# Kernel optimization log

Measured on AMD Instinct MI355X. Metric: run time of the kernel, lower is better.

Reference implementation:

```python
"""Two-layer bidirectional hybrid encoder trunk (interleaved token mixers).

Layer i uses token mixer (i mod 2):
  mixer 0: windowed grouped-query attention (+-128 tokens), learned per-head sink logit,
           rotary positions, computed over banded 128-query blocks;
  mixer 1: short gated convolution y = W_out(B * conv3(C * (W_in x))), centred width-3 depthwise conv.
Every layer is followed by a gated MLP whose gate branch passes through a centred depthwise
width-3 convolution over positions before SiLU. Sandwich RMSNorm around every sub-layer.

Inputs:  x (BATCH, SEQ, D_MODEL) float32, positions (SEQ,) int32, plus parameters.
Output:  (BATCH, SEQ, D_MODEL).
"""
import math
import jax, jax.numpy as jnp
from jax import lax

D_MODEL = 1024
BATCH = 16
SEQ = 2048
DEPTH = 2

N_MIXERS = 2
N_HEADS = 16
N_KV_HEADS = 4
HEAD_DIM = 64
GROUP = N_HEADS // N_KV_HEADS
Q_DIM = N_HEADS * HEAD_DIM
KV_DIM = N_KV_HEADS * HEAD_DIM
QKV_DIM = Q_DIM + 2 * KV_DIM
WINDOW = 128
BLOCK = 128
ROPE_THETA = 10000.0
CONV_WIDTH = 3
CONV_DIM = D_MODEL
D_FF = 2816
RMS_EPS = 1e-6
NEG_INF = -1e30
N_ATTN_LAYERS = (DEPTH + 1) // 2
N_CONV_LAYERS = DEPTH // 2


def _rmsnorm(x, g):
    xf = x.astype(jnp.float32)
    y = xf * lax.rsqrt(jnp.mean(xf * xf, axis=-1, keepdims=True) + RMS_EPS)
    return (y * g.astype(jnp.float32)).astype(x.dtype)


def _dwconv3(x, w):
    xp = jnp.pad(x, ((0, 0), (1, 1), (0, 0)))
    return xp[:, :-2] * w[0] + xp[:, 1:-1] * w[1] + xp[:, 2:] * w[2]


def _rope_tables(positions, dtype):
    inv_freq = ROPE_THETA ** (-jnp.arange(0, HEAD_DIM, 2, dtype=jnp.float32) / HEAD_DIM)
    ang = positions.astype(jnp.float32)[:, None] * inv_freq[None, :]
    ang = jnp.concatenate([ang, ang], axis=-1)
    return jnp.cos(ang).astype(dtype), jnp.sin(ang).astype(dtype)


def _rotate_half(x):
    x1, x2 = jnp.split(x, 2, axis=-1)
    return jnp.concatenate([-x2, x1], axis=-1)


def _windowed_gqa(h, w_qkv, sink, w_o, cos, sin):
    B, S, _ = h.shape
    nb = S // BLOCK
    qkv = h @ w_qkv
    q = qkv[..., :Q_DIM].reshape(B, S, N_KV_HEADS, GROUP, HEAD_DIM)
    k = qkv[..., Q_DIM:Q_DIM + KV_DIM].reshape(B, S, N_KV_HEADS, HEAD_DIM)
    v = qkv[..., Q_DIM + KV_DIM:].reshape(B, S, N_KV_HEADS, HEAD_DIM)
    cq, sq = cos[None, :, None, None, :], sin[None, :, None, None, :]
    ck, sk = cos[None, :, None, :], sin[None, :, None, :]
    q = q * cq + _rotate_half(q) * sq
    k = k * ck + _rotate_half(k) * sk

    q_blk = q.reshape(B, nb, BLOCK, N_KV_HEADS, GROUP, HEAD_DIM).transpose(1, 0, 2, 3, 4, 5)

    def band(t):
        tp = jnp.pad(t, ((0, 0), (BLOCK, BLOCK), (0, 0), (0, 0)))
        tp = tp.reshape(B, nb + 2, BLOCK, N_KV_HEADS, HEAD_DIM)
        win = jnp.concatenate([tp[:, 0:nb], tp[:, 1:nb + 1], tp[:, 2:nb + 2]], axis=2)
        return win.transpose(1, 0, 2, 3, 4)

    k_win, v_win = band(k), band(v)
    r = jnp.arange(BLOCK)[:, None]
    t = jnp.arange(3 * BLOCK)[None, :]
    in_band = jnp.abs(t - BLOCK - r) <= WINDOW
    sink_f = sink.astype(jnp.float32).reshape(N_KV_HEADS, GROUP)[None, :, :, None, None]
    scale = 1.0 / math.sqrt(HEAD_DIM)

    def one_block(args):
        blk, qb, kb, vb = args
        k_pos = blk * BLOCK - BLOCK + t
        valid = in_band & (k_pos >= 0) & (k_pos < S)
        s = jnp.einsum('bqngd,bknd->bngqk', qb, kb).astype(jnp.float32) * scale
        s = jnp.where(valid[None, None, None], s, NEG_INF)
        m = jnp.maximum(jnp.max(s, axis=-1, keepdims=True), sink_f)
        p = jnp.exp(s - m)
        denom = jnp.sum(p, axis=-1, keepdims=True) + jnp.exp(sink_f - m)
        p = (p / denom).astype(vb.dtype)
        return jnp.einsum('bngqk,bknd->bqngd', p, vb)

    o = lax.map(one_block, (jnp.arange(nb), q_blk, k_win, v_win))
    o = o.transpose(1, 0, 2, 3, 4, 5).reshape(B, S, Q_DIM)
    return o @ w_o


def _short_conv_mixer(h, w_in, conv_w, w_out):
    bcx = h @ w_in
    b_gate, c_gate, xv = jnp.split(bcx, 3, axis=-1)
    y = b_gate * _dwconv3(c_gate * xv, conv_w)
    return y @ w_out


def _conv_glu_ffn(h, w_gate_up, conv_w, w_down):
    gu = h @ w_gate_up
    g, u = jnp.split(gu, 2, axis=-1)
    return (jax.nn.silu(_dwconv3(g, conv_w)) * u) @ w_down


def setup_inputs(seed: int = 0) -> dict:
    key = jax.random.key(seed)
    ks = jax.random.split(key, 12)
    f32 = jnp.float32

    def dense(k, shape, fan_in):
        return jax.random.normal(k, shape, f32) * fan_in ** -0.5

    return {
        "x": jax.random.normal(ks[0], (BATCH, SEQ, D_MODEL), f32),
        "positions": jnp.arange(SEQ, dtype=jnp.int32),
        "attn_w_qkv": dense(ks[1], (N_ATTN_LAYERS, D_MODEL, QKV_DIM), D_MODEL),
        "attn_sink": 0.5 * jax.random.normal(ks[2], (N_ATTN_LAYERS, N_HEADS), f32),
        "attn_w_o": dense(ks[3], (N_ATTN_LAYERS, Q_DIM, D_MODEL), Q_DIM),
        "conv_w_in": dense(ks[4], (N_CONV_LAYERS, D_MODEL, 3 * CONV_DIM), D_MODEL),
        "conv_w": dense(ks[5], (N_CONV_LAYERS, CONV_WIDTH, CONV_DIM), CONV_WIDTH),
        "conv_w_out": dense(ks[6], (N_CONV_LAYERS, CONV_DIM, D_MODEL), CONV_DIM),
        "norm_gains": 1.0 + 0.05 * jax.random.normal(ks[7], (DEPTH, 4, D_MODEL), f32),
        "ffn_w_gate_up": dense(ks[8], (DEPTH, D_MODEL, 2 * D_FF), D_MODEL),
        "ffn_conv_w": dense(ks[9], (DEPTH, CONV_WIDTH, D_FF), CONV_WIDTH),
        "ffn_w_down": dense(ks[10], (DEPTH, D_FF, D_MODEL), D_FF),
    }


def reference(x, positions, attn_w_qkv, attn_sink, attn_w_o, conv_w_in, conv_w, conv_w_out,
              norm_gains, ffn_w_gate_up, ffn_conv_w, ffn_w_down):
    cos, sin = _rope_tables(positions, x.dtype)
    h = x
    for i in range(DEPTH):
        g_pre_mix, g_post_mix, g_pre_ffn, g_post_ffn = (norm_gains[i, j] for j in range(4))
        hn = _rmsnorm(h, g_pre_mix)
        if i % N_MIXERS == 0:
            a = i // N_MIXERS
            mix = _windowed_gqa(hn, attn_w_qkv[a], attn_sink[a], attn_w_o[a], cos, sin)
        else:
            c = i // N_MIXERS
            mix = _short_conv_mixer(hn, conv_w_in[c], conv_w[c], conv_w_out[c])
        h = h + _rmsnorm(mix, g_post_mix)
        f = _conv_glu_ffn(_rmsnorm(h, g_pre_ffn), ffn_w_gate_up[i], ffn_conv_w[i], ffn_w_down[i])
        h = h + _rmsnorm(f, g_post_ffn)
    return h
```

## Files before the change

kernel.hip:

```cpp
#include <hip/hip_runtime.h>
#include <hip/hip_cooperative_groups.h>
#include <cstdio>
#include <cstdint>
namespace cg = cooperative_groups;
namespace pg8 {
#define PG8_LAS __attribute__((address_space(3)))
typedef unsigned short bf16_t;
typedef short bf16x8 __attribute__((ext_vector_type(8)));
typedef float f32x4 __attribute__((ext_vector_type(4)));
typedef unsigned u32x4 __attribute__((ext_vector_type(4)));
constexpr int BM = 256, BK = 64, HALF = 128, HTB = HALF * BK * 2  , STAGE_BYTES = 8 * HTB, NXCD = 8, WGM = 8;

__host__ __device__ __forceinline__ int lds_byte(int r, int c) { const int st = (r >> 4) * 2 + (c >> 5), rr = r & 15, cc = c & 31, ob = rr * 64 + cc * 2; return st * 1024 + (ob ^ (((ob >> 9) & 1) << 5)); }
__host__ __device__ __forceinline__ void stage_rc(int b, int& R, int& C) { const int st = b / 1024, sb = b % 1024, swz = sb ^ (((sb >> 9) & 1) << 5); R = (st >> 1) * 16 + swz / 64; C = (st & 1) * 32 + (swz % 64) / 2; }
__host__ __device__ __forceinline__ int perm32(int rho) { const int n = rho >> 4, i = rho & 15; return 8 * (i >> 2) + 4 * n + (i & 3); }

typedef unsigned u32x2 __attribute__((ext_vector_type(2)));
struct Unit { int pm, pn, w; };
struct Gemm { const bf16_t* A; const bf16_t* Bt; int M, N, K; const bf16_t* A2; const bf16_t* Bt2; };

struct StaticOrder {
    int nM, nN, nwg, G, c, n2;
    __host__ __device__ void init(int M, int N, int G_, int c_, int n2_ = 0) { nM = M / BM; nN = N / BM; nwg = nM * nN; G = G_; c = c_; n2 = n2_; }
    __host__ __device__ bool next(int i, Unit& u) const {
        const long L = (long)i * G + c; if (L >= nwg + n2) return false;
        if (L >= nwg) { u.w = 1; u.pm = 0; u.pn = (int)(L - nwg); return true; }
        u.w = 0;
        int wgid = (int)L; { const int q = nwg / NXCD, r = nwg % NXCD, xcd = wgid % NXCD, off = wgid / NXCD; wgid = (xcd < r ? xcd * (q + 1) : r * (q + 1) + (xcd - r) * q) + off; }
        const int nig = WGM * nN, gid = wgid / nig, fm = gid * WGM, gsz = (nM - fm) < WGM ? (nM - fm) : WGM;
        u.pm = fm + ((wgid % nig) % gsz); u.pn = (wgid % nig) / gsz; return true;
    }
    __device__ __forceinline__ void a_ready(const Unit&) const {}
    __device__ __forceinline__ void done(const Unit&) const {}
};

__device__ __forceinline__ unsigned cvt_pk_bf16(float lo, float hi) { unsigned r; asm volatile("v_cvt_pk_bf16_f32 %0, %1, %2" : "=v"(r) : "v"(lo), "v"(hi)); return r; }
__device__ __forceinline__ u32x4 pack8(const f32x4 a, const f32x4 b) { u32x4 w; w.x = cvt_pk_bf16(a[0], a[1]); w.y = cvt_pk_bf16(a[2], a[3]); w.z = cvt_pk_bf16(b[0], b[1]); w.w = cvt_pk_bf16(b[2], b[3]); return w; }
__device__ __forceinline__ f32x4 bf_lo4(const u32x4 w) { return (f32x4){__uint_as_float(w.x << 16), __uint_as_float(w.x & 0xffff0000u), __uint_as_float(w.y << 16), __uint_as_float(w.y & 0xffff0000u)}; }
__device__ __forceinline__ f32x4 bf_hi4(const u32x4 w) { return (f32x4){__uint_as_float(w.z << 16), __uint_as_float(w.z & 0xffff0000u), __uint_as_float(w.w << 16), __uint_as_float(w.w & 0xffff0000u)}; }

struct EpiStore {
    static constexpr bool PERM = true, AFTER_DRAIN = false;
    bf16_t* O; int ldc;
    __device__ __forceinline__ void operator()(const f32x4 (&acc)[2][2][4][2], const Unit& u, int wr, int wc, int fr, int fq) const {
        const int row0 = u.pm * BM + wr * 64 + fr, col0 = u.pn * BM + wc * 32 + 8 * fq;
#pragma unroll
        for (int ai = 0; ai < 2; ++ai)
#pragma unroll
            for (int m = 0; m < 4; ++m) { bf16_t* rowp = O + (size_t)(row0 + ai * HALF + m * 16) * ldc + col0;
#pragma unroll
                for (int bj = 0; bj < 2; ++bj) *(u32x4*)(rowp + bj * HALF) = pack8(acc[ai][bj][m][0], acc[ai][bj][m][1]); }
    }
};

struct EpiQKV {
    static constexpr bool PERM = true, AFTER_DRAIN = false;
    bf16_t* Q; long offK, offV; const float* rcos; const float* rsin; float qscale; int mtok;
    __device__ __forceinline__ void operator()(const f32x4 (&acc)[2][2][4][2], const Unit& u, int wr, int wc, int fr, int fq) const {
        const bool isv = u.w != 0, isq = u.pn < 4;
        bf16_t* base = Q + (isv ? offV : (isq ? 0L : offK)); const int ldc = isv ? mtok : (isq ? 1024 : 256), colt = (isv || isq) ? u.pn * BM : 0; const float sc = (!isv && isq) ? qscale : 1.0f;
        const int i0 = 4 * ((wc & 1) * 4 + fq);
#pragma unroll
        for (int ai = 0; ai < 2; ++ai)
#pragma unroll
            for (int m = 0; m < 4; ++m) {
                const int row = u.pm * BM + ai * HALF + wr * 64 + m * 16 + fr, s = row & 2047;
                f32x4 c = (f32x4){1.f, 1.f, 1.f, 1.f}, sn = (f32x4){0.f, 0.f, 0.f, 0.f};
                if (!isv) { c = *(const f32x4*)(rcos + s * 32 + i0) * sc; sn = *(const f32x4*)(rsin + s * 32 + i0) * sc; }
                bf16_t* rowp = base + (size_t)row * ldc + colt + wc * 32 + 8 * fq;
#pragma unroll
                for (int bj = 0; bj < 2; ++bj) { const f32x4 x1 = acc[ai][bj][m][0], x2 = acc[ai][bj][m][1];
                    *(u32x4*)(rowp + bj * HALF) = pack8(x1 * c - x2 * sn, x2 * c + x1 * sn); }
                if (m & 1) asm volatile("" ::: "memory");
            }
    }
};

struct EpiCX {
    static constexpr bool PERM = true, AFTER_DRAIN = false;
    bf16_t* P;
    __device__ __forceinline__ void operator()(const f32x4 (&acc)[2][2][4][2], const Unit& u, int wr, int wc, int fr, int fq) const {
        const int row0 = u.pm * BM + wr * 64 + fr, col0 = u.pn * HALF + wc * 32 + 8 * fq;
#pragma unroll
        for (int ai = 0; ai < 2; ++ai)
#pragma unroll
            for (int m = 0; m < 4; ++m)
                *(u32x4*)(P + (size_t)(row0 + ai * HALF + m * 16) * 1024 + col0) = pack8(acc[ai][0][m][0] * acc[ai][1][m][0], acc[ai][0][m][1] * acc[ai][1][m][1]);
    }
};

template <int MODE> struct EpiConv {
    static constexpr bool PERM = true, AFTER_DRAIN = false;
    const bf16_t* G; const float* cw; bf16_t* O; int ldc;
    __device__ __forceinline__ void operator()(const f32x4 (&acc)[2][2][4][2], const Unit& u, int wr, int wc, int fr, int fq) const {
        const int row0 = u.pm * BM + wr * 64 + fr;
#pragma unroll
        for (int bj = 0; bj < 2; ++bj) {
            const int col = u.pn * BM + bj * HALF + wc * 32 + 8 * fq;
            const f32x4 w0a = *(const f32x4*)(cw + col), w0b = *(const f32x4*)(cw + col + 4);
            const f32x4 w1a = *(const f32x4*)(cw + ldc + col), w1b = *(const f32x4*)(cw + ldc + col + 4);
            const f32x4 w2a = *(const f32x4*)(cw + 2 * ldc + col), w2b = *(const f32x4*)(cw + 2 * ldc + col + 4);
#pragma unroll
            for (int ai = 0; ai < 2; ++ai)
#pragma unroll
                for (int m = 0; m < 4; ++m) {
                    const int row = row0 + ai * HALF + m * 16, s = row & 2047;
                    const bf16_t* gp = G + (size_t)row * ldc + col;
                    const u32x4 zc = *(const u32x4*)gp;
                    u32x4 zp = (u32x4){0u, 0u, 0u, 0u}, zn = (u32x4){0u, 0u, 0u, 0u};
                    if (s > 0) zp = *(const u32x4*)(gp - ldc);
                    if (s < 2047) zn = *(const u32x4*)(gp + ldc);
                    f32x4 za = w0a * bf_lo4(zp) + w1a * bf_lo4(zc) + w2a * bf_lo4(zn);
                    f32x4 zb = w0b * bf_hi4(zp) + w1b * bf_hi4(zc) + w2b * bf_hi4(zn);
                    f32x4 oa, ob;
                    if (MODE == 0) { oa = acc[ai][bj][m][0] * za; ob = acc[ai][bj][m][1] * zb; }
                    else {
#pragma unroll
                        for (int e = 0; e < 4; ++e) {
                            oa[e] = za[e] * __builtin_amdgcn_rcpf(1.0f + __builtin_amdgcn_exp2f(za[e] * -1.4426950408889634f)) * acc[ai][bj][m][0][e];
                            ob[e] = zb[e] * __builtin_amdgcn_rcpf(1.0f + __builtin_amdgcn_exp2f(zb[e] * -1.4426950408889634f)) * acc[ai][bj][m][1][e]; }
                    }
                    *(u32x4*)(O + (size_t)row * ldc + col) = pack8(oa, ob);
                    if (m & 1) asm volatile("" ::: "memory");
                }
        }
    }
};

__device__ __forceinline__ float dpp_shr1(float oldv, float src) { return __int_as_float(__builtin_amdgcn_update_dpp(__float_as_int(oldv), __float_as_int(src), 0x111, 0xf, 0xf, false)); }
__device__ __forceinline__ float dpp_shl1(float oldv, float src) { return __int_as_float(__builtin_amdgcn_update_dpp(__float_as_int(oldv), __float_as_int(src), 0x101, 0xf, 0xf, false)); }
__device__ __forceinline__ float dpp_ror1(float src) { return __int_as_float(__builtin_amdgcn_update_dpp(0, __float_as_int(src), 0x121, 0xf, 0xf, false)); }
__device__ __forceinline__ float dpp_ror15(float src) { return __int_as_float(__builtin_amdgcn_update_dpp(0, __float_as_int(src), 0x12F, 0xf, 0xf, false)); }
struct EpiGU {
    static constexpr bool PERM = true, AFTER_DRAIN = false;
    const bf16_t* GH; const float* cw; bf16_t* ACT; PG8_LAS unsigned char* xlds; int ff;
    __device__ __forceinline__ void operator()(const f32x4 (&acc)[2][2][4][2], const Unit& u, int wr, int wc, int fr, int fq) const {
        const int colg = 32 * wc + 8 * fq, ch0 = u.pn * HALF + colg, pmod = u.pm & 7;
        f32x4 w0[2], w1[2], w2[2];
#pragma unroll
        for (int n = 0; n < 2; ++n) { w0[n] = *(const f32x4*)(cw + ch0 + 4 * n); w1[n] = *(const f32x4*)(cw + ff + ch0 + 4 * n); w2[n] = *(const f32x4*)(cw + 2 * ff + ch0 + 4 * n); }
        f32x4 top[2], bot[2];
#pragma unroll
        for (int n = 0; n < 2; ++n) { top[n] = (f32x4){0.f, 0.f, 0.f, 0.f}; bot[n] = (f32x4){0.f, 0.f, 0.f, 0.f}; }
        if (wr == 0 && fr == 0 && pmod != 0) { const u32x4 v = *(const u32x4*)(GH + (size_t)(2 * u.pm) * (2 * ff) + u.pn * BM + colg); top[0] = bf_lo4(v); top[1] = bf_hi4(v); }
        if (wr == 1 && fr == 15 && pmod != 7) { const u32x4 v = *(const u32x4*)(GH + (size_t)(2 * (u.pm + 1) + 1) * (2 * ff) + u.pn * BM + colg); bot[0] = bf_lo4(v); bot[1] = bf_hi4(v); }
        PG8_LAS float* XF = (PG8_LAS float*)xlds; PG8_LAS float* XL = XF + 4 * HALF;
        if (fr == 0) {
#pragma unroll
            for (int ai = 0; ai < 2; ++ai)
#pragma unroll
                for (int n = 0; n < 2; ++n) *(PG8_LAS f32x4*)(XF + (2 * ai + wr) * HALF + colg + 4 * n) = acc[ai][0][0][n];
        }
        if (fr == 15) {
#pragma unroll
            for (int ai = 0; ai < 2; ++ai)
#pragma unroll
                for (int n = 0; n < 2; ++n) *(PG8_LAS f32x4*)(XL + (2 * ai + wr) * HALF + colg + 4 * n) = acc[ai][0][3][n];
        }
        asm volatile("s_waitcnt lgkmcnt(0)" ::: "memory"); __builtin_amdgcn_s_barrier(); asm volatile("" ::: "memory");
#pragma unroll
        for (int ai = 0; ai < 2; ++ai) {
            const int k = 2 * ai + wr;
            f32x4 pr[2], nx[2];
#pragma unroll
            for (int n = 0; n < 2; ++n) {
                pr[n] = (k == 0) ? top[n] : *(const PG8_LAS f32x4*)(XL + (k - 1) * HALF + colg + 4 * n);
                nx[n] = (k == 3) ? bot[n] : *(const PG8_LAS f32x4*)(XF + ((k + 1) & 3) * HALF + colg + 4 * n);
            }
#pragma unroll
            for (int m = 0; m < 4; ++m) {
                f32x4 o[2];
#pragma unroll
                for (int n = 0; n < 2; ++n)
#pragma unroll
                    for (int e = 0; e < 4; ++e) {
                        const float g = acc[ai][0][m][n][e];
                        const float oldp = (m == 0) ? pr[n][e] : dpp_ror1(acc[ai][0][m > 0 ? m - 1 : 0][n][e]);
                        const float oldn = (m == 3) ? nx[n][e] : dpp_ror15(acc[ai][0][m < 3 ? m + 1 : 3][n][e]);
                        const float P = dpp_shr1(oldp, g), N = dpp_shl1(oldn, g);
                        const float z = w0[n][e] * P + w1[n][e] * g + w2[n][e] * N;
                        o[n][e] = z * __builtin_amdgcn_rcpf(1.0f + __builtin_amdgcn_exp2f(z * -1.4426950408889634f)) * acc[ai][1][m][n][e];
                    }
                *(u32x4*)(ACT + (size_t)(u.pm * BM + ai * HALF + wr * 64 + m * 16 + fr) * ff + ch0) = pack8(o[0], o[1]);
            }
        }
    }
};

template <class Epi, class Sched, bool ALIGN_EPI = false, bool SP2 = false>
__device__ __forceinline__ void gemm_phase(PG8_LAS unsigned char* lds, const Gemm g, const Sched& S, const Epi& E) {
    int tid_ = threadIdx.x; asm volatile("" : "+v"(tid_));
    const int tid = tid_, wid = __builtin_amdgcn_readfirstlane(tid >> 6), lane = tid & 63, wr = wid >> 2, wc = wid & 3, fr = lane & 15, fq = lane >> 4;
    const int K = g.K, nt = K / BK;
    unsigned voffA[2], voffB[2];
#pragma unroll
    for (int i = 0; i < 2; ++i) { int R, C; stage_rc(tid * 16 + i * 8192, R, C); const int Rb = Epi::PERM ? ((R & ~31) + perm32(R & 31)) : R;
        voffA[i] = (unsigned)(R * K + C) * 2u; voffB[i] = (unsigned)(Rb * K + C) * 2u; }
    const size_t kstep = (size_t)(BK * 2);
    const size_t hstep = (size_t)HALF * K * 2;
    const size_t tstep = 2 * hstep;
    const unsigned ldsw = (unsigned)wid * 1024u;
    const int aoff = lds_byte(wr * 64 + fr, fq * 8), boff = lds_byte(wc * 32 + fr, fq * 8);
#define PG8_SA(b, h) (((b) * 2 + (h)) * HTB)
#define PG8_SB(b, h) ((4 + (b) * 2 + (h)) * HTB)
#define PG8_STAGE(bufoff, gbase, voff) do { _Pragma("unroll") for (int _i = 0; _i < 2; ++_i) \
        __builtin_amdgcn_global_load_lds((const unsigned*)((const char*)(gbase) + (voff)[_i]), (PG8_LAS unsigned*)(lds + (bufoff) + ldsw + _i * 8192), 16, 0, 0); } while (0)
#define PG8_LDA(dst, b, h) do { _Pragma("unroll") for (int m = 0; m < 4; ++m) _Pragma("unroll") for (int k = 0; k < 2; ++k) dst[m][k] = *(const PG8_LAS bf16x8*)(lds + PG8_SA(b, h) + aoff + m * 2048 + k * 1024); } while (0)
#define PG8_LDB(dst, b, h) do { _Pragma("unroll") for (int n = 0; n < 2; ++n) _Pragma("unroll") for (int k = 0; k < 2; ++k) dst[n][k] = *(const PG8_LAS bf16x8*)(lds + PG8_SB(b, h) + boff + n * 2048 + k * 1024); } while (0)
#define PG8_MMA(ai, bj, At, Bt) do { __builtin_amdgcn_s_setprio(1); _Pragma("unroll") for (int m = 0; m < 4; ++m) _Pragma("unroll") for (int n = 0; n < 2; ++n) _Pragma("unroll") for (int k = 0; k < 2; ++k) \
        acc[ai][bj][m][n] = __builtin_amdgcn_mfma_f32_16x16x32_bf16(Bt[n][k], At[m][k], acc[ai][bj][m][n], 0, 0, 0); __builtin_amdgcn_s_setprio(0); } while (0)
#define PG8_WAIT_V(n) asm volatile("s_waitcnt vmcnt(" #n ")" ::: "memory")
#define PG8_WAIT_L(n) asm volatile("s_waitcnt lgkmcnt(" #n ")" ::: "memory")
#define PG8_BAR __builtin_amdgcn_s_barrier()
#define PG8_SCHED __builtin_amdgcn_sched_barrier(0)
    Unit cur, nxt; int ui = 0;
    if (!S.next(0, cur)) return;
    f32x4 acc[2][2][4][2];
#pragma unroll
    for (int a = 0; a < 2; ++a)
#pragma unroll
        for (int b = 0; b < 2; ++b)
#pragma unroll
            for (int m = 0; m < 4; ++m)
#pragma unroll
                for (int n = 0; n < 2; ++n) acc[a][b][m][n] = (f32x4){0.f, 0.f, 0.f, 0.f};
    bf16x8 At[4][2], B0[2][2], B1[2][2];
    const char* cA = (const char*)(cur.w ? g.A2 : g.A) + (size_t)cur.pm * tstep; const char* cB = (const char*)(cur.w ? g.Bt2 : g.Bt) + (size_t)cur.pn * tstep;
    S.a_ready(cur);
    if constexpr (SP2) {
        PG8_STAGE(PG8_SB(0, 0), cB, voffB); PG8_STAGE(PG8_SB(0, 1), cB + hstep, voffB); PG8_STAGE(PG8_SA(0, 0), cA, voffA); PG8_STAGE(PG8_SA(0, 1), cA + hstep, voffA);
        if (wr == 1) PG8_BAR;
        PG8_WAIT_V(2); PG8_BAR;
        PG8_STAGE(PG8_SB(1, 0), cB + kstep, voffB); PG8_STAGE(PG8_SA(1, 0), cA + kstep, voffA); PG8_STAGE(PG8_SB(1, 1), cB + hstep + kstep, voffB);
        PG8_WAIT_V(6); PG8_BAR;
    } else {
        PG8_STAGE(PG8_SB(0, 0), cB, voffB); PG8_STAGE(PG8_SA(0, 0), cA, voffA); PG8_STAGE(PG8_SB(0, 1), cB + hstep, voffB); PG8_STAGE(PG8_SA(0, 1), cA + hstep, voffA);
        if (wr == 1) PG8_BAR;
        PG8_WAIT_V(4); PG8_BAR;
        PG8_STAGE(PG8_SB(1, 0), cB + kstep, voffB); PG8_STAGE(PG8_SA(1, 0), cA + kstep, voffA); PG8_STAGE(PG8_SB(1, 1), cB + hstep + kstep, voffB);
        PG8_WAIT_V(6); PG8_BAR;
    }
    for (;;) {
        const bool has_next = S.next(ui + 1, nxt);
        const char* nA = has_next ? (const char*)(nxt.w ? g.A2 : g.A) + (size_t)nxt.pm * tstep : cA; const char* nB = has_next ? (const char*)(nxt.w ? g.Bt2 : g.Bt) + (size_t)nxt.pn * tstep : cB;
        for (int t = 0; t < nt; t += 2) {
            const bool last = (t == nt - 2);
            const char* a1 = cA + (size_t)(t + 1) * kstep;
            const char* a2 = last ? nA : cA + (size_t)(t + 2) * kstep; const char* b2 = last ? nB : cB + (size_t)(t + 2) * kstep;
            const char* a3 = a2 + kstep; const char* b3 = b2 + kstep;
            if (last && has_next) S.a_ready(nxt);
            if constexpr (SP2) {
            PG8_LDB(B0, 0, 0); PG8_LDB(B1, 0, 1); PG8_SCHED; PG8_LDA(At, 0, 0); PG8_STAGE(PG8_SA(1, 1), a1 + hstep, voffA);
            PG8_WAIT_V(8); PG8_WAIT_L(0); PG8_BAR; PG8_MMA(0, 0, At, B0); PG8_MMA(0, 1, At, B1); PG8_BAR; PG8_SCHED;
            PG8_LDA(At, 0, 1); PG8_STAGE(PG8_SB(0, 0), b2, voffB); PG8_STAGE(PG8_SB(0, 1), b2 + hstep, voffB); PG8_STAGE(PG8_SA(0, 0), a2, voffA);
            PG8_WAIT_V(8); PG8_WAIT_L(0); PG8_BAR; PG8_MMA(1, 0, At, B0); PG8_MMA(1, 1, At, B1); PG8_BAR; PG8_SCHED;
            PG8_LDB(B0, 1, 0); PG8_LDB(B1, 1, 1); PG8_SCHED; PG8_LDA(At, 1, 0); PG8_STAGE(PG8_SA(0, 1), a2 + hstep, voffA);
            PG8_WAIT_V(8); PG8_WAIT_L(0); PG8_BAR; PG8_MMA(0, 0, At, B0); PG8_MMA(0, 1, At, B1); PG8_BAR; PG8_SCHED;
            PG8_LDA(At, 1, 1); PG8_STAGE(PG8_SB(1, 0), b3, voffB); PG8_STAGE(PG8_SB(1, 1), b3 + hstep, voffB); PG8_STAGE(PG8_SA(1, 0), a3, voffA);
            PG8_WAIT_V(8); PG8_WAIT_L(0); PG8_BAR; PG8_MMA(1, 0, At, B0); PG8_MMA(1, 1, At, B1); PG8_BAR; PG8_SCHED;
            } else {
            PG8_LDB(B0, 0, 0); PG8_SCHED; PG8_LDA(At, 0, 0); PG8_STAGE(PG8_SA(1, 1), a1 + hstep, voffA);
            PG8_WAIT_L(8); PG8_BAR; PG8_WAIT_L(0); PG8_MMA(0, 0, At, B0); PG8_BAR; PG8_SCHED;
            PG8_LDB(B1, 0, 1); PG8_STAGE(PG8_SB(0, 0), b2, voffB);
            PG8_BAR; PG8_WAIT_L(0); PG8_MMA(0, 1, At, B1); PG8_BAR;
            PG8_LDA(At, 0, 1); PG8_STAGE(PG8_SA(0, 0), a2, voffA);
            PG8_BAR; PG8_WAIT_L(0); PG8_MMA(1, 0, At, B0); PG8_BAR; PG8_SCHED;
            PG8_STAGE(PG8_SB(0, 1), b2 + hstep, voffB);
            PG8_WAIT_V(6); PG8_BAR; PG8_MMA(1, 1, At, B1); PG8_BAR;
            PG8_LDB(B0, 1, 0); PG8_SCHED; PG8_LDA(At, 1, 0); PG8_STAGE(PG8_SA(0, 1), a2 + hstep, voffA);
            PG8_WAIT_L(8); PG8_BAR; PG8_WAIT_L(0); PG8_MMA(0, 0, At, B0); PG8_BAR; PG8_SCHED;
            PG8_LDB(B1, 1, 1); PG8_STAGE(PG8_SB(1, 0), b3, voffB);
            PG8_BAR; PG8_WAIT_L(0); PG8_MMA(0, 1, At, B1); PG8_BAR;
            PG8_LDA(At, 1, 1); PG8_STAGE(PG8_SA(1, 0), a3, voffA);
            PG8_BAR; PG8_WAIT_L(0); PG8_MMA(1, 0, At, B0); PG8_BAR; PG8_SCHED;
            PG8_STAGE(PG8_SB(1, 1), b3 + hstep, voffB);
            PG8_WAIT_V(6); PG8_BAR; PG8_MMA(1, 1, At, B1); PG8_BAR;
            }
        }
        if constexpr (ALIGN_EPI) { if (wr == 0) PG8_BAR; }
        if constexpr (!Epi::AFTER_DRAIN) { E(acc, cur, wr, wc, fr, fq); S.done(cur); }
        if (!has_next) break;
#pragma unroll
        for (int a = 0; a < 2; ++a)
#pragma unroll
            for (int b = 0; b < 2; ++b)
#pragma unroll
                for (int m = 0; m < 4; ++m)
#pragma unroll
                    for (int n = 0; n < 2; ++n) acc[a][b][m][n] = (f32x4){0.f, 0.f, 0.f, 0.f};
        cur = nxt; cA = nA; cB = nB; ++ui;
        if constexpr (ALIGN_EPI) { if (wr == 1) PG8_BAR; }
    }
    PG8_WAIT_V(0);
    if constexpr (!ALIGN_EPI) { if (wr == 0) PG8_BAR; }
    PG8_BAR;
    if constexpr (Epi::AFTER_DRAIN) { E.fused(acc, cur, wr, wc, fr, fq, lds, wid, lane); S.done(cur); }
#undef PG8_SA
#undef PG8_SB
#undef PG8_STAGE
#undef PG8_LDA
#undef PG8_LDB
#undef PG8_MMA
#undef PG8_WAIT_V
#undef PG8_WAIT_L
#undef PG8_BAR
#undef PG8_SCHED
}
}

constexpr int BATCH = 16, SEQ = 2048, DM = 1024, MTOK = BATCH * SEQ, NQKV = 1536, FF = 2816, NH = 16, NKV = 4, HD = 64;
constexpr float RMS_EPS = 1e-6f, LOG2E = 1.4426950408889634f;
constexpr int NWAVES = 8;
#define LAS __attribute__((address_space(3)))
typedef unsigned short bf16;
typedef float f32x4 __attribute__((ext_vector_type(4)));
typedef float f32x16 __attribute__((ext_vector_type(16)));
typedef unsigned u32x4 __attribute__((ext_vector_type(4)));
typedef unsigned u32x2 __attribute__((ext_vector_type(2)));
typedef short bf16x8 __attribute__((ext_vector_type(8)));

constexpr size_t MiB = 1u << 20;
constexpr size_t WS_WQKV = 0, WS_WO = 3 * MiB, WS_WIN = 5 * MiB, WS_WOUT = 11 * MiB, WS_WGU = 13 * MiB  , WS_WD = 35 * MiB  ;
constexpr size_t WS_ROPE = 46 * MiB;
constexpr size_t WS_CTL = 46 * MiB + 768 * 1024;
constexpr size_t WS_XNB = 47 * MiB;
constexpr size_t WS_GH = 48 * MiB;
constexpr size_t WS_XN = 52 * MiB;
constexpr size_t WS_Y = 116 * MiB;
constexpr size_t WS_ACT = 180 * MiB;
constexpr size_t WS_Q = 180 * MiB, WS_K = 244 * MiB, WS_VT = 260 * MiB;
constexpr size_t WS_P = 180 * MiB, WS_Y2 = 244 * MiB;
constexpr size_t WS_END = 356 * MiB;

constexpr int LDS_BYTES = 147456, LDS_BARST = 131072 + 64, LDS_XCH = 131072 + 1024;
constexpr int BAR_WORDS = 3456;

__device__ __forceinline__ unsigned f2bf(float f) { unsigned u = __builtin_bit_cast(unsigned, f); return (u + 0x7fffu + ((u >> 16) & 1u)) >> 16; }
__device__ __forceinline__ unsigned pk2(float lo, float hi) { return f2bf(lo) | (f2bf(hi) << 16); }
__device__ __forceinline__ float wave_sum(float v) {
#pragma unroll
    for (int o = 1; o < 64; o <<= 1) v += __shfl_xor(v, o);
    return v;
}

#define RLX_AGENT __ATOMIC_RELAXED, __HIP_MEMORY_SCOPE_AGENT
#define XB_TMO      128
#define XB_XCNT(j)  (256  + 64 * (j))
#define XB_XSUB(j)  (1280 + 64 * (j))
#define XB_XGEN(j)  (2304 + 64 * (j))
#define XB_TOP      3328
#define XB_TOPGEN   3392
#define XCD_BAR_WORDS 3456
#define XB_SPIN_CAP (1u << 18)

__device__ __forceinline__ unsigned xb_ld(unsigned* p)              { return __hip_atomic_load(p, __ATOMIC_RELAXED, __HIP_MEMORY_SCOPE_AGENT); }
__device__ __forceinline__ unsigned xb_add(unsigned* p, unsigned v) { return __hip_atomic_fetch_add(p, v, __ATOMIC_RELAXED, __HIP_MEMORY_SCOPE_AGENT); }
__device__ __forceinline__ unsigned xb_xcc_id() { return (unsigned)__builtin_amdgcn_s_getreg((3 << 11) | 20) & 0xFu; }
#define XB_SPIN(cond, bar) do { unsigned _sp = 0; while (cond) { __builtin_amdgcn_s_sleep(1); \
    if ((++_sp & 255u) == 0u) { if (xb_ld(&(bar)[XB_TMO])) break; if (_sp > XB_SPIN_CAP) { atomicAdd(&(bar)[XB_TMO], 1u); break; } } } } while (0)

struct XcdBarrier {
    unsigned* bar; unsigned x;
    volatile LAS unsigned* st;
};

__device__ __forceinline__ XcdBarrier xcd_barrier_post(unsigned* bar, volatile LAS unsigned* st) {
    XcdBarrier b; b.bar = bar; b.x = xb_xcc_id(); b.st = st;
    if (threadIdx.x == 0) (void)xb_add(&bar[XB_XCNT(b.x)], 1u);
    return b;
}
__device__ __forceinline__ void xcd_barrier_complete(unsigned* bar, unsigned x, unsigned& nloc, unsigned& nx) {
    const unsigned G = gridDim.x * gridDim.y * gridDim.z;
    unsigned sum, cnt, mine, sp = 0u;
    for (;;) {
        sum = 0u; cnt = 0u; mine = 0u;
#pragma unroll
        for (unsigned j = 0; j < 16; ++j) { const unsigned c = xb_ld(&bar[XB_XCNT(j)]); sum += c; cnt += (c > 0u) ? 1u : 0u; mine = (j == x) ? c : mine; }
        if (sum == G) break;
        __builtin_amdgcn_s_sleep(1);
        if ((++sp & 255u) == 0u) { if (xb_ld(&bar[XB_TMO])) break; if (sp > XB_SPIN_CAP) { atomicAdd(&bar[XB_TMO], 1u); break; } }
    }
    nloc = mine > 0u ? mine : 1u; nx = cnt > 0u ? cnt : 1u;
}

__device__ __forceinline__ void xcd_barrier(const XcdBarrier& b) {
    asm volatile("s_waitcnt vmcnt(0)" ::: "memory");
    __syncthreads();
    if (threadIdx.x == 0) {
        unsigned* bar = b.bar;
        __builtin_amdgcn_s_waitcnt(0);
        unsigned nloc = b.st[0], nx = b.st[1];
        if (nloc == 0u) { xcd_barrier_complete(bar, b.x, nloc, nx); b.st[0] = nloc; b.st[1] = nx; }
        const unsigned old = xb_add(&bar[XB_XSUB(b.x)], 1u);
        const unsigned gen = old / nloc;
        if (old + 1u == (gen + 1u) * nloc) {
            __builtin_amdgcn_fence(__ATOMIC_RELEASE, "agent");
            asm volatile("s_waitcnt vmcnt(0)" ::: "memory");
            const unsigned og = xb_add(&bar[XB_TOP], 1u);
            const unsigned tg = og / nx;
            if (og + 1u == (tg + 1u) * nx) xb_add(&bar[XB_TOPGEN], 1u);
            else XB_SPIN(xb_ld(&bar[XB_TOPGEN]) == tg, bar);
            __builtin_amdgcn_fence(__ATOMIC_ACQUIRE, "agent");
            xb_add(&bar[XB_XGEN(b.x)], 1u);
            asm volatile("s_waitcnt vmcnt(0)" ::: "memory");
        } else {
            XB_SPIN(xb_ld(&bar[XB_XGEN(b.x)]) == gen, bar);
            __builtin_amdgcn_fence(__ATOMIC_ACQUIRE, "agent");
            asm volatile("s_waitcnt vmcnt(0)" ::: "memory");
        }
    }
    __syncthreads();
}

namespace att {
constexpr int KSTR = 144, VSTR = 776, LDS_K = 0, LDS_V = 384 * KSTR;
__device__ __forceinline__ int crow(int r, int hi) { return (r & 3) + 8 * (r >> 2) + 4 * hi; }
#define MFMA32(a, b, c) __builtin_amdgcn_mfma_f32_32x32x16_bf16((a), (b), (c), 0, 0, 0)
__device__ __forceinline__ void attn_phase(LAS unsigned char* lds, bf16* Q, const bf16* Kg, const bf16* Vt, const float* sink) {
    int tid_ = threadIdx.x; asm volatile("" : "+v"(tid_));
    const int tid = tid_, lane = tid & 63, wid = __builtin_amdgcn_readfirstlane(tid >> 6), i32 = lane & 31, hi = lane >> 5;
    for (int u = blockIdx.x; u < BATCH * 16 * NKV; u += gridDim.x) {
        const int kvh = u & 3, blk = (u >> 2) & 15, b = u >> 6;
        const int tlo = blk == 0 ? 128 : 0, thi = blk == 15 ? 256 : 384;
        const long tok0 = (long)b * SEQ + blk * 128 - 128;
#pragma unroll
        for (int j = 0; j < 6; ++j) { const int id = tid + 512 * j, t = id >> 3, c = id & 7;
            if (t >= tlo && t < thi) { const u32x4 v = *(const u32x4*)(Kg + (tok0 + t) * 256 + kvh * 64 + c * 8); *(LAS u32x4*)(lds + LDS_K + t * KSTR + c * 16) = v; } }
#pragma unroll
        for (int j = 0; j < 6; ++j) { const int id = tid + 512 * j, d = id / 48, ch = id % 48, t = ch * 8;
            if (t >= tlo && t < thi) { const u32x4 v = *(const u32x4*)(Vt + (size_t)(kvh * 64 + d) * MTOK + tok0 + t);
                LAS u32x2* p = (LAS u32x2*)(lds + LDS_V + d * VSTR + ch * 16); p[0] = (u32x2){v.x, v.y}; p[1] = (u32x2){v.z, v.w}; } }
        __syncthreads();
        const int g = wid >> 1, r0 = (wid & 1) * 64, h = kvh * 4 + g;
        const long qrow0 = (long)b * SEQ + blk * 128 + r0;
        bf16x8 qf[2][4];
#pragma unroll
        for (int qt = 0; qt < 2; ++qt)
#pragma unroll
            for (int dc = 0; dc < 4; ++dc) qf[qt][dc] = *(const bf16x8*)(Q + (qrow0 + qt * 32 + i32) * 1024 + h * 64 + dc * 16 + hi * 8);
        f32x16 o[2][2];
#pragma unroll
        for (int a = 0; a < 2; ++a)
#pragma unroll
            for (int c = 0; c < 2; ++c)
#pragma unroll
                for (int r = 0; r < 16; ++r) o[a][c][r] = 0.f;
        const float sink2 = sink[h] * LOG2E;
        float mrun[2] = {sink2, sink2}, lrun[2] = {0.f, 0.f};
        const int ktlo = (tlo > r0 ? tlo : r0) >> 5, kthi = (thi < r0 + 320 ? thi : r0 + 320) >> 5;
        for (int kt = ktlo; kt < kthi; ++kt) {
            const int t0 = kt * 32;
            f32x16 s[2];
#pragma unroll
            for (int r = 0; r < 16; ++r) { s[0][r] = 0.f; s[1][r] = 0.f; }
#pragma unroll
            for (int dc = 0; dc < 4; ++dc) { const bf16x8 kf = *(const LAS bf16x8*)(lds + LDS_K + (t0 + i32) * KSTR + dc * 32 + hi * 16);
                s[0] = MFMA32(kf, qf[0][dc], s[0]); s[1] = MFMA32(kf, qf[1][dc], s[1]); }
            bf16x8 vf[2][2];
#pragma unroll
            for (int dt = 0; dt < 2; ++dt)
#pragma unroll
                for (int c = 0; c < 2; ++c) { const LAS unsigned char* vp = lds + LDS_V + (dt * 32 + i32) * VSTR + (t0 + 16 * c + 4 * hi) * 2;
                    const u32x2 lo = *(const LAS u32x2*)vp, hh = *(const LAS u32x2*)(vp + 16); vf[dt][c] = __builtin_bit_cast(bf16x8, (u32x4){lo.x, lo.y, hh.x, hh.y}); }
            const bool full = (t0 >= r0 + 63) && (t0 + 31 <= r0 + 256);
            if (!full) {
#pragma unroll
                for (int qt = 0; qt < 2; ++qt) { const int rq = r0 + qt * 32 + i32;
#pragma unroll
                    for (int r = 0; r < 16; ++r) { const int t = t0 + crow(r, hi); if (t < rq || t > rq + 256) s[qt][r] = -1e30f; } }
            }
#pragma unroll
            for (int qt = 0; qt < 2; ++qt) {
                float mx = s[qt][0];
#pragma unroll
                for (int r = 1; r < 16; ++r) mx = fmaxf(mx, s[qt][r]);
                mx = fmaxf(mx, __shfl_xor(mx, 32));
                const float mn = fmaxf(mrun[qt], mx), alpha = __builtin_amdgcn_exp2f(mrun[qt] - mn);
                mrun[qt] = mn; float ls = 0.f;
#pragma unroll
                for (int r = 0; r < 16; ++r) { const float p = __builtin_amdgcn_exp2f(s[qt][r] - mn); s[qt][r] = p; ls += p; }
                lrun[qt] = lrun[qt] * alpha + ls;
#pragma unroll
                for (int r = 0; r < 16; ++r) { o[qt][0][r] *= alpha; o[qt][1][r] *= alpha; }
                u32x4 p0, p1;
                p0.x = pg8::cvt_pk_bf16(s[qt][0], s[qt][1]); p0.y = pg8::cvt_pk_bf16(s[qt][2], s[qt][3]); p0.z = pg8::cvt_pk_bf16(s[qt][4], s[qt][5]); p0.w = pg8::cvt_pk_bf16(s[qt][6], s[qt][7]);
                p1.x = pg8::cvt_pk_bf16(s[qt][8], s[qt][9]); p1.y = pg8::cvt_pk_bf16(s[qt][10], s[qt][11]); p1.z = pg8::cvt_pk_bf16(s[qt][12], s[qt][13]); p1.w = pg8::cvt_pk_bf16(s[qt][14], s[qt][15]);
                const bf16x8 pf0 = __builtin_bit_cast(bf16x8, p0), pf1 = __builtin_bit_cast(bf16x8, p1);
#pragma unroll
                for (int dt = 0; dt < 2; ++dt) { o[qt][dt] = MFMA32(vf[dt][0], pf0, o[qt][dt]); o[qt][dt] = MFMA32(vf[dt][1], pf1, o[qt][dt]); }
            }
        }
#pragma unroll
        for (int qt = 0; qt < 2; ++qt) {
            const float lt = lrun[qt] + __shfl_xor(lrun[qt], 32) + __builtin_amdgcn_exp2f(sink2 - mrun[qt]);
            const float inv = 1.0f / lt;
            bf16* orow = Q + (qrow0 + qt * 32 + i32) * 1024 + h * 64 + 4 * hi;
#pragma unroll
            for (int dt = 0; dt < 2; ++dt)
#pragma unroll
                for (int r4 = 0; r4 < 4; ++r4) { u32x2 w; w.x = pg8::cvt_pk_bf16(o[qt][dt][4 * r4] * inv, o[qt][dt][4 * r4 + 1] * inv); w.y = pg8::cvt_pk_bf16(o[qt][dt][4 * r4 + 2] * inv, o[qt][dt][4 * r4 + 3] * inv);
                    *(u32x2*)(orow + dt * 32 + 8 * r4) = w; }
        }
        __syncthreads();
    }
}
}

__device__ __forceinline__ void row_pass(const float* rin, const bf16* y, const float* gpost, const float* gnext, float* rout, bf16* xn, bf16* xnb) {
    int tid_ = threadIdx.x; asm volatile("" : "+v"(tid_)); const int lane = tid_ & 63, wave = __builtin_amdgcn_readfirstlane(tid_ >> 6);
    const int gw = blockIdx.x * NWAVES + wave, NGW = gridDim.x * NWAVES;
    for (int row = gw; row < MTOK; row += NGW) {
        const size_t off = (size_t)row * DM + 4 * lane;
        f32x4 yv[4], hv[4]; float ss = 0.f;
#pragma unroll
        for (int j = 0; j < 4; ++j) { const u32x2 w = *(const u32x2*)(y + off + 256 * j);
            yv[j] = (f32x4){__uint_as_float(w.x << 16), __uint_as_float(w.x & 0xffff0000u), __uint_as_float(w.y << 16), __uint_as_float(w.y & 0xffff0000u)};
            ss += (yv[j][0] * yv[j][0] + yv[j][1] * yv[j][1]) + (yv[j][2] * yv[j][2] + yv[j][3] * yv[j][3]); }
        const float rstd = 1.0f / sqrtf(wave_sum(ss) * (1.0f / DM) + RMS_EPS);
        float s2 = 0.f;
#pragma unroll
        for (int j = 0; j < 4; ++j) { const f32x4 g = *(const f32x4*)(gpost + 4 * lane + 256 * j), r = *(const f32x4*)(rin + off + 256 * j);
            hv[j] = r + (yv[j] * rstd) * g; *(f32x4*)(rout + off + 256 * j) = hv[j];
            s2 += (hv[j][0] * hv[j][0] + hv[j][1] * hv[j][1]) + (hv[j][2] * hv[j][2] + hv[j][3] * hv[j][3]); }
        if (gnext) {
            const float rstd2 = 1.0f / sqrtf(wave_sum(s2) * (1.0f / DM) + RMS_EPS);
#pragma unroll
            for (int j = 0; j < 4; ++j) { const f32x4 g = *(const f32x4*)(gnext + 4 * lane + 256 * j); const f32x4 v = (hv[j] * rstd2) * g;
                u32x2 w; w.x = pk2(v[0], v[1]); w.y = pk2(v[2], v[3]); *(u32x2*)(xn + off + 256 * j) = w;
                const int rl = row & 255;
                if (rl == 255 && row + 1 < MTOK) *(u32x2*)(xnb + (size_t)(2 * ((row + 1) >> 8)) * DM + 4 * lane + 256 * j) = w;
                if (rl == 0) *(u32x2*)(xnb + (size_t)(2 * (row >> 8) + 1) * DM + 4 * lane + 256 * j) = w; }
        }
    }
}
__device__ __forceinline__ void norm_rows(const float* x, const float* g, bf16* xn) {
    int tid_ = threadIdx.x; asm volatile("" : "+v"(tid_)); const int lane = tid_ & 63, wave = __builtin_amdgcn_readfirstlane(tid_ >> 6);
    const int gw = blockIdx.x * NWAVES + wave, NGW = gridDim.x * NWAVES;
    for (int row = gw; row < MTOK; row += NGW) {
        const size_t off = (size_t)row * DM + 4 * lane;
        f32x4 v[4]; float ss = 0.f;
#pragma unroll
        for (int j = 0; j < 4; ++j) { v[j] = *(const f32x4*)(x + off + 256 * j); ss += (v[j][0] * v[j][0] + v[j][1] * v[j][1]) + (v[j][2] * v[j][2] + v[j][3] * v[j][3]); }
        const float rstd = 1.0f / sqrtf(wave_sum(ss) * (1.0f / DM) + RMS_EPS);
#pragma unroll
        for (int j = 0; j < 4; ++j) { const f32x4 gg = *(const f32x4*)(g + 4 * lane + 256 * j); const f32x4 o = (v[j] * rstd) * gg;
            u32x2 w; w.x = pk2(o[0], o[1]); w.y = pk2(o[2], o[3]); *(u32x2*)(xn + off + 256 * j) = w; }
    }
}

__device__ __forceinline__ int map_col(int mode, int n) {
    if (mode == 1) {
        if (n >= 1280) return n;
        const int p = n & 63, j = p >> 3, e = p & 7; return (n & ~63) + (e < 4 ? 4 * j + e : 32 + 4 * j + (e - 4));
    }
    if (mode == 2) {
        if (n >= 2048) return n - 2048;
        const int j = n >> 8, hsel = (n >> 7) & 1, i = n & 127; return 1024 + hsel * 1024 + 128 * j + i;
    }
    if (mode == 3) { const int j = n >> 8, hsel = (n >> 7) & 1, i = n & 127; return hsel * FF + 128 * j + i; }
    return n;
}
__device__ __forceinline__ void transpose_item(const float* W, int K, int N, bf16* WT, int mode, LAS float* scr, int item, int lane) {
    const int nblk = N / 32, kb = item / nblk, nb = item % nblk, k0 = 64 * kb, n0 = 32 * nb;
    const int src = map_col(mode, n0 + (lane & 31));
#pragma unroll 8
    for (int i = 0; i < 32; ++i) { const int kk = 2 * i + (lane >> 5); scr[kk * 33 + (lane & 31)] = W[(size_t)(k0 + kk) * N + src]; }
    asm volatile("s_waitcnt lgkmcnt(0)" ::: "memory");
    const int c = lane & 7;
#pragma unroll
    for (int j = 0; j < 4; ++j) { const int n = (lane >> 3) + 8 * j; const LAS float* s = scr + (8 * c) * 33 + n;
        u32x4 o; o.x = pk2(s[0 * 33], s[1 * 33]); o.y = pk2(s[2 * 33], s[3 * 33]); o.z = pk2(s[4 * 33], s[5 * 33]); o.w = pk2(s[6 * 33], s[7 * 33]);
        *(u32x4*)(WT + (size_t)(n0 + n) * K + k0 + 8 * c) = o; }
    asm volatile("s_waitcnt lgkmcnt(0)" ::: "memory");
}
__device__ const float INV_FREQ[32] = {1.000000000e+00f, 7.498942614e-01f, 5.623413324e-01f, 4.216965139e-01f, 3.162277639e-01f, 2.371373773e-01f, 1.778279394e-01f, 1.333521307e-01f, 1.000000015e-01f, 7.498941571e-02f, 5.623413250e-02f, 4.216965288e-02f, 3.162277490e-02f, 2.371373773e-02f, 1.778279431e-02f, 1.333521493e-02f, 9.999999776e-03f, 7.498941850e-03f, 5.623413250e-03f, 4.216964822e-03f, 3.162277630e-03f, 2.371373586e-03f, 1.778279431e-03f, 1.333521446e-03f, 1.000000047e-03f, 7.498942432e-04f, 5.623413017e-04f, 4.216965172e-04f, 3.162277571e-04f, 2.371373703e-04f, 1.778279402e-04f, 1.333521504e-04f};
__device__ __forceinline__ void sincos_f64(float angf, float& c, float& s) {
    const double a = (double)angf, k = __builtin_rint(a * 0.63661977236758134308);
    double r = __builtin_fma(-k, 1.57079632679489655800e+00, a); r = __builtin_fma(-k, 6.12323399573676603587e-17, r);
    const double r2 = r * r;
    double sp = -1.0 / 1307674368000.0; sp = sp * r2 + 1.0 / 6227020800.0; sp = sp * r2 - 1.0 / 39916800.0; sp = sp * r2 + 1.0 / 362880.0; sp = sp * r2 - 1.0 / 5040.0; sp = sp * r2 + 1.0 / 120.0; sp = sp * r2 - 1.0 / 6.0; sp = sp * r2 + 1.0;
    double cp = 1.0 / 20922789888000.0; cp = cp * r2 - 1.0 / 87178291200.0; cp = cp * r2 + 1.0 / 479001600.0; cp = cp * r2 - 1.0 / 3628800.0; cp = cp * r2 + 1.0 / 40320.0; cp = cp * r2 - 1.0 / 720.0; cp = cp * r2 + 1.0 / 24.0; cp = cp * r2 - 0.5; cp = cp * r2 + 1.0;
    const double sr = sp * r, cr = cp; const int q = (int)((long long)k & 3);
    const double cc = (q == 0) ? cr : (q == 1) ? -sr : (q == 2) ? -cr : sr;
    const double sv = (q == 0) ? sr : (q == 1) ? cr : (q == 2) ? -sr : -cr;
    c = (float)cc; s = (float)sv;
}

#ifndef PHASES
#define PHASES 0xffff
#endif
#define PH(k) ((PHASES >> (k)) & 1)
struct Args { const float* in[12]; float* out; unsigned char* ws; };

typedef const Args __attribute__((address_space(4)))* ArgsP;
#define PTRS ArgsP ap_ = (ArgsP)__builtin_amdgcn_kernarg_segment_ptr(); asm volatile("" : "+s"(ap_)); \
    unsigned char* ws = ap_->ws; (void)ws; \
    const float* x = ap_->in[0]; const int* positions = (const int*)ap_->in[1]; const float* w_qkv = ap_->in[2]; const float* sink = ap_->in[3]; const float* w_o = ap_->in[4]; \
    const float* w_in = ap_->in[5]; const float* conv_w = ap_->in[6]; const float* w_out = ap_->in[7]; const float* gains = ap_->in[8]; const float* w_gu = ap_->in[9]; \
    const float* ffn_cw = ap_->in[10]; const float* w_dn = ap_->in[11]; float* out = ap_->out; \
    bf16* Wqkv_t = (bf16*)(ws + WS_WQKV); bf16* Wo_t = (bf16*)(ws + WS_WO); bf16* Win_t = (bf16*)(ws + WS_WIN); bf16* Wout_t = (bf16*)(ws + WS_WOUT); \
    bf16* Wgu_t = (bf16*)(ws + WS_WGU); bf16* Wd_t = (bf16*)(ws + WS_WD); float* rcos = (float*)(ws + WS_ROPE); float* rsin = rcos + SEQ * 32; \
    bf16* XN = (bf16*)(ws + WS_XN); bf16* XNB = (bf16*)(ws + WS_XNB); bf16* GH = (bf16*)(ws + WS_GH); (void)XNB; (void)GH; bf16* Y = (bf16*)(ws + WS_Y); bf16* ACT = (bf16*)(ws + WS_ACT); \
    bf16* QB = (bf16*)(ws + WS_Q); bf16* KB = (bf16*)(ws + WS_K); bf16* VT = (bf16*)(ws + WS_VT); bf16* PB = (bf16*)(ws + WS_P); bf16* Y2 = (bf16*)(ws + WS_Y2); \
    (void)x; (void)positions; (void)w_qkv; (void)sink; (void)w_o; (void)w_in; (void)conv_w; (void)w_out; (void)gains; (void)w_gu; (void)ffn_cw; (void)w_dn; (void)out; \
    (void)Wqkv_t; (void)Wo_t; (void)Win_t; (void)Wout_t; (void)Wgu_t; (void)Wd_t; (void)rcos; (void)rsin; (void)XN; (void)Y; (void)ACT; (void)QB; (void)KB; (void)VT; (void)PB; (void)Y2; \
    const int G = gridDim.x; (void)G

__global__ void __launch_bounds__(NWAVES * 64, 2) fwd_megakernel(Args args) {
    extern __shared__ __attribute__((aligned(16))) unsigned char lds_raw[];
    LAS unsigned char* lds = (LAS unsigned char*)lds_raw;
    cg::grid_group grid = cg::this_grid();
#define SYNC() do { ArgsP bp_ = (ArgsP)__builtin_amdgcn_kernarg_segment_ptr(); XcdBarrier b_; b_.bar = (unsigned*)(bp_->ws + WS_CTL); b_.x = xb_xcc_id(); b_.st = (volatile LAS unsigned*)(lds + LDS_BARST); xcd_barrier(b_); } while (0)
    if (threadIdx.x == 0) { ((volatile LAS unsigned*)(lds + LDS_BARST))[0] = 0u; ((volatile LAS unsigned*)(lds + LDS_BARST))[1] = 0u; }
    if (blockIdx.x == 0) { unsigned* ctl = (unsigned*)(args.ws + WS_CTL); for (int i = threadIdx.x; i < BAR_WORDS; i += NWAVES * 64) ctl[i] = 0u; }
    __syncthreads();

    if (PH(0)) {
        PTRS;
        int tid_ = threadIdx.x; asm volatile("" : "+v"(tid_)); const int tid = tid_, lane = tid & 63, wave = __builtin_amdgcn_readfirstlane(tid >> 6);
        LAS float* scr = (LAS float*)(lds + wave * 16384);
        const int gw = blockIdx.x * NWAVES + wave, NGW = G * NWAVES;
        constexpr int I_QKV = 16 * (NQKV / 32), I_O = 16 * 32, I_IN = 16 * 96, I_OUT = 16 * 32, I_GU = 16 * (2 * FF / 32), I_D = (FF / 64) * 32;
        constexpr int NITEMS = I_QKV + I_O + I_IN + I_OUT + 2 * I_GU + 2 * I_D;
        for (int it = gw; it < NITEMS; it += NGW) {
            int r = it;
            if (r < I_QKV) { transpose_item(w_qkv, DM, NQKV, Wqkv_t, 1, scr, r, lane); continue; } r -= I_QKV;
            if (r < I_O) { transpose_item(w_o, DM, DM, Wo_t, 0, scr, r, lane); continue; } r -= I_O;
            if (r < I_IN) { transpose_item(w_in, DM, 3 * DM, Win_t, 2, scr, r, lane); continue; } r -= I_IN;
            if (r < I_OUT) { transpose_item(w_out, DM, DM, Wout_t, 0, scr, r, lane); continue; } r -= I_OUT;
            if (r < I_GU) { transpose_item(w_gu, DM, 2 * FF, Wgu_t, 3, scr, r, lane); continue; } r -= I_GU;
            if (r < I_GU) { transpose_item(w_gu + (size_t)DM * 2 * FF, DM, 2 * FF, Wgu_t + (size_t)2 * FF * DM, 3, scr, r, lane); continue; } r -= I_GU;
            if (r < I_D) { transpose_item(w_dn, FF, DM, Wd_t, 0, scr, r, lane); continue; } r -= I_D;
            transpose_item(w_dn + (size_t)FF * DM, FF, DM, Wd_t + (size_t)DM * FF, 0, scr, r, lane);
        }
        for (int e = blockIdx.x * (NWAVES * 64) + tid; e < SEQ * 32; e += G * NWAVES * 64) {
            const int s = e >> 5, i = e & 31; const float ang = (float)positions[s] * INV_FREQ[i];
            float c, sn; sincos_f64(ang, c, sn); rcos[e] = c; rsin[e] = sn;
        }
        norm_rows(x, gains, XN);
    }
    grid.sync();
    if (threadIdx.x == 0) (void)xb_add(&((unsigned*)(args.ws + WS_CTL))[XB_XCNT(xb_xcc_id())], 1u);
    if (PH(1)) {
        PTRS;
        pg8::Gemm g{XN, Wqkv_t, MTOK, 1280, DM, Wqkv_t + (size_t)1280 * DM, XN}; pg8::StaticOrder S; S.init(MTOK, 1280, G, (int)blockIdx.x, MTOK / 256);
        pg8::EpiQKV E{QB, (long)((WS_K - WS_Q) / 2), (long)((WS_VT - WS_Q) / 2), rcos, rsin, 0.125f * LOG2E, MTOK};
        pg8::gemm_phase<pg8::EpiQKV, pg8::StaticOrder, true, true>(lds, g, S, E);
    }
    SYNC();
    if (PH(2)) { PTRS; att::attn_phase(lds, QB, KB, VT, sink); }
    SYNC();
    if (PH(3)) {
        PTRS;
        pg8::Gemm g{QB, Wo_t, MTOK, DM, DM, nullptr, nullptr}; pg8::StaticOrder S; S.init(MTOK, DM, G, (int)blockIdx.x);
        pg8::EpiStore E{Y, DM};
        pg8::gemm_phase<pg8::EpiStore, pg8::StaticOrder, true, true>(lds, g, S, E);
    }
    SYNC();
    if (PH(4)) { PTRS; row_pass(x, Y, gains + 1 * DM, gains + 2 * DM, out, XN, XNB); }
    SYNC();
#pragma unroll 1
    for (int layer = 0; layer < 2; ++layer) {
        if (PH(5) && layer == 1) {
            if (PH(7)) {
                PTRS;
                pg8::Gemm g{XN, Win_t, MTOK, 2048, DM, nullptr, nullptr}; pg8::StaticOrder S; S.init(MTOK, 2048, G, (int)blockIdx.x);
                pg8::EpiCX E{PB};
                pg8::gemm_phase<pg8::EpiCX, pg8::StaticOrder, true, true>(lds, g, S, E);
            }
            SYNC();
            if (PH(8)) {
                PTRS;
                pg8::Gemm g{XN, Win_t + (size_t)2048 * DM, MTOK, DM, DM, nullptr, nullptr}; pg8::StaticOrder S; S.init(MTOK, DM, G, (int)blockIdx.x);
                pg8::EpiConv<0> E{PB, conv_w, Y2, DM};
                pg8::gemm_phase<pg8::EpiConv<0>, pg8::StaticOrder, true, true>(lds, g, S, E);
            }
            SYNC();
            if (PH(9)) {
                PTRS;
                pg8::Gemm g{Y2, Wout_t, MTOK, DM, DM, nullptr, nullptr}; pg8::StaticOrder S; S.init(MTOK, DM, G, (int)blockIdx.x);
                pg8::EpiStore E{Y, DM};
                pg8::gemm_phase<pg8::EpiStore, pg8::StaticOrder, true, true>(lds, g, S, E);
            }
            SYNC();
            { PTRS; row_pass(out, Y, gains + 5 * DM, gains + 6 * DM, out, XN, XNB); }
            SYNC();
        }
        if (!PH(6)) continue;
        if (PH(10)) {
            PTRS; const bf16* Wg = Wgu_t + (size_t)layer * 2 * FF * DM;
            pg8::Gemm g{XNB, Wg, 256, 2 * FF, DM, nullptr, nullptr}; pg8::StaticOrder S; S.init(256, 2 * FF, G, (int)blockIdx.x);
            pg8::EpiStore E{GH, 2 * FF};
            pg8::gemm_phase<pg8::EpiStore, pg8::StaticOrder, true, true>(lds, g, S, E);
        }
        SYNC();
        if (PH(11)) {
            PTRS; const bf16* Wg = Wgu_t + (size_t)layer * 2 * FF * DM;
            pg8::Gemm g{XN, Wg, MTOK, 2 * FF, DM, nullptr, nullptr}; pg8::StaticOrder S; S.init(MTOK, 2 * FF, G, (int)blockIdx.x);
            pg8::EpiGU E{GH, ffn_cw + (size_t)layer * 3 * FF, ACT, lds + LDS_XCH, FF};
            pg8::gemm_phase<pg8::EpiGU, pg8::StaticOrder, true, true>(lds, g, S, E);
        }
        SYNC();
        if (PH(12)) {
            PTRS; const bf16* Wd = Wd_t + (size_t)layer * DM * FF;
            pg8::Gemm g{ACT, Wd, MTOK, DM, FF, nullptr, nullptr}; pg8::StaticOrder S; S.init(MTOK, DM, G, (int)blockIdx.x);
            pg8::EpiStore E{Y, DM};
            pg8::gemm_phase<pg8::EpiStore, pg8::StaticOrder, true, true>(lds, g, S, E);
        }
        SYNC();
        { PTRS; row_pass(out, Y, gains + (layer * 4 + 3) * DM, layer == 0 ? gains + 4 * DM : nullptr, out, XN, XNB); }
        if (layer == 0) SYNC();
    }
}

extern "C" void kernel_launch(void* const* d_in, const int* in_sizes, int n_in, void* d_out, int out_size, void* d_ws, size_t ws_size, hipStream_t stream) {
    static int grid = 0;
    if (grid == 0) {
        if (n_in != 12 || in_sizes[0] != MTOK * DM || out_size != MTOK * DM || ws_size < WS_END) { fprintf(stderr, "kernel_launch: unexpected shapes / workspace (n_in %d, in0 %d, out %d, ws %zu)\n", n_in, n_in > 0 ? in_sizes[0] : -1, out_size, ws_size); grid = -1; return; }
        int dev = 0, cus = 0, per_cu = 0;
        hipGetDevice(&dev); hipDeviceGetAttribute(&cus, hipDeviceAttributeMultiprocessorCount, dev);
        if (hipFuncSetAttribute((const void*)fwd_megakernel, hipFuncAttributeMaxDynamicSharedMemorySize, LDS_BYTES) != hipSuccess) { fprintf(stderr, "kernel_launch: hipFuncSetAttribute failed\n"); grid = -1; return; }
        if (hipOccupancyMaxActiveBlocksPerMultiprocessor(&per_cu, (const void*)fwd_megakernel, NWAVES * 64, LDS_BYTES) != hipSuccess || per_cu < 1) { fprintf(stderr, "kernel_launch: occupancy query says %d\n", per_cu); per_cu = 1; }
        (void)hipGetLastError();
        grid = cus * per_cu;
    }
    if (grid < 0) return;
    Args a{};
    for (int i = 0; i < 12; ++i) a.in[i] = (const float*)d_in[i];
    a.out = (float*)d_out; a.ws = (unsigned char*)d_ws;
    void* kargs[] = {&a};
    hipError_t e = hipLaunchCooperativeKernel((const void*)fwd_megakernel, dim3(grid), dim3(NWAVES * 64), kargs, LDS_BYTES, stream);
    if (e != hipSuccess) fprintf(stderr, "kernel_launch: cooperative launch failed: %s (grid %d)\n", hipGetErrorString(e), grid);
}
```

Measured before the change: 2.058 ms.

## Fold RMSNorm gains into weights and apply row scale in GEMM epilogues

The pre-norm gains are multiplied into the transposed weights at setup, and each row's rstd is stored in a small array and applied inside the QKV, conv and gate-up GEMM epilogues. This lets the row passes write the un-normalised residual (as bf16) as the GEMM input instead of a separately normalised tensor, and drops the fp32 residual round trip through the output buffer. It cuts memory traffic in the seam passes at the cost of extra per-row scale loads in the epilogues and a bf16 residual stream, which can lose precision. It also adds phase-repeat and probe macros for timing experiments, off by default.

Result: faster. 1.825 ms (-11.3%).

```diff
diff --git a/kernel.hip b/kernel.hip
--- a/kernel.hip
+++ b/kernel.hip
@@ -55,7 +55,7 @@
 
 struct EpiQKV {
     static constexpr bool PERM = true, AFTER_DRAIN = false;
-    bf16_t* Q; long offK, offV; const float* rcos; const float* rsin; float qscale; int mtok;
+    bf16_t* Q; long offK, offV; const float* rcos; const float* rsin; const float* rs; float qscale; int mtok;
     __device__ __forceinline__ void operator()(const f32x4 (&acc)[2][2][4][2], const Unit& u, int wr, int wc, int fr, int fq) const {
         const bool isv = u.w != 0, isq = u.pn < 4;
         bf16_t* base = Q + (isv ? offV : (isq ? 0L : offK)); const int ldc = isv ? mtok : (isq ? 1024 : 256), colt = (isv || isq) ? u.pn * BM : 0; const float sc = (!isv && isq) ? qscale : 1.0f;
@@ -66,10 +66,11 @@
             for (int m = 0; m < 4; ++m) {
                 const int row = u.pm * BM + ai * HALF + wr * 64 + m * 16 + fr, s = row & 2047;
                 f32x4 c = (f32x4){1.f, 1.f, 1.f, 1.f}, sn = (f32x4){0.f, 0.f, 0.f, 0.f};
-                if (!isv) { c = *(const f32x4*)(rcos + s * 32 + i0) * sc; sn = *(const f32x4*)(rsin + s * 32 + i0) * sc; }
+                if (!isv) { const float rr = rs[row] * sc; c = *(const f32x4*)(rcos + s * 32 + i0) * rr; sn = *(const f32x4*)(rsin + s * 32 + i0) * rr; }
                 bf16_t* rowp = base + (size_t)row * ldc + colt + wc * 32 + 8 * fq;
 #pragma unroll
-                for (int bj = 0; bj < 2; ++bj) { const f32x4 x1 = acc[ai][bj][m][0], x2 = acc[ai][bj][m][1];
+                for (int bj = 0; bj < 2; ++bj) { f32x4 x1 = acc[ai][bj][m][0], x2 = acc[ai][bj][m][1];
+                    if (isv) { const float* rp = rs + u.pn * BM + bj * HALF + wc * 32 + 8 * fq; x1 = x1 * *(const f32x4*)rp; x2 = x2 * *(const f32x4*)(rp + 4); }
                     *(u32x4*)(rowp + bj * HALF) = pack8(x1 * c - x2 * sn, x2 * c + x1 * sn); }
                 if (m & 1) asm volatile("" ::: "memory");
             }
@@ -78,20 +79,20 @@
 
 struct EpiCX {
     static constexpr bool PERM = true, AFTER_DRAIN = false;
-    bf16_t* P;
+    bf16_t* P; const float* rs;
     __device__ __forceinline__ void operator()(const f32x4 (&acc)[2][2][4][2], const Unit& u, int wr, int wc, int fr, int fq) const {
         const int row0 = u.pm * BM + wr * 64 + fr, col0 = u.pn * HALF + wc * 32 + 8 * fq;
 #pragma unroll
         for (int ai = 0; ai < 2; ++ai)
 #pragma unroll
-            for (int m = 0; m < 4; ++m)
-                *(u32x4*)(P + (size_t)(row0 + ai * HALF + m * 16) * 1024 + col0) = pack8(acc[ai][0][m][0] * acc[ai][1][m][0], acc[ai][0][m][1] * acc[ai][1][m][1]);
+            for (int m = 0; m < 4; ++m) { const int row = row0 + ai * HALF + m * 16; const float r1 = rs[row], r2 = r1 * r1;
+                *(u32x4*)(P + (size_t)row * 1024 + col0) = pack8(acc[ai][0][m][0] * acc[ai][1][m][0] * r2, acc[ai][0][m][1] * acc[ai][1][m][1] * r2); }
     }
 };
 
 template <int MODE> struct EpiConv {
     static constexpr bool PERM = true, AFTER_DRAIN = false;
-    const bf16_t* G; const float* cw; bf16_t* O; int ldc;
+    const bf16_t* G; const float* cw; bf16_t* O; int ldc; const float* rs;
     __device__ __forceinline__ void operator()(const f32x4 (&acc)[2][2][4][2], const Unit& u, int wr, int wc, int fr, int fq) const {
         const int row0 = u.pm * BM + wr * 64 + fr;
 #pragma unroll
@@ -104,7 +105,7 @@
             for (int ai = 0; ai < 2; ++ai)
 #pragma unroll
                 for (int m = 0; m < 4; ++m) {
-                    const int row = row0 + ai * HALF + m * 16, s = row & 2047;
+                    const int row = row0 + ai * HALF + m * 16, s = row & 2047; const float rr = rs[row];
                     const bf16_t* gp = G + (size_t)row * ldc + col;
                     const u32x4 zc = *(const u32x4*)gp;
                     u32x4 zp = (u32x4){0u, 0u, 0u, 0u}, zn = (u32x4){0u, 0u, 0u, 0u};
@@ -113,7 +114,7 @@
                     f32x4 za = w0a * bf_lo4(zp) + w1a * bf_lo4(zc) + w2a * bf_lo4(zn);
                     f32x4 zb = w0b * bf_hi4(zp) + w1b * bf_hi4(zc) + w2b * bf_hi4(zn);
                     f32x4 oa, ob;
-                    if (MODE == 0) { oa = acc[ai][bj][m][0] * za; ob = acc[ai][bj][m][1] * zb; }
+                    if (MODE == 0) { oa = acc[ai][bj][m][0] * za * rr; ob = acc[ai][bj][m][1] * zb * rr; }
                     else {
 #pragma unroll
                         for (int e = 0; e < 4; ++e) {
@@ -133,17 +134,25 @@
 __device__ __forceinline__ float dpp_ror15(float src) { return __int_as_float(__builtin_amdgcn_update_dpp(0, __float_as_int(src), 0x12F, 0xf, 0xf, false)); }
 struct EpiGU {
     static constexpr bool PERM = true, AFTER_DRAIN = false;
-    const bf16_t* GH; const float* cw; bf16_t* ACT; PG8_LAS unsigned char* xlds; int ff;
-    __device__ __forceinline__ void operator()(const f32x4 (&acc)[2][2][4][2], const Unit& u, int wr, int wc, int fr, int fq) const {
+    const bf16_t* GH; const float* cw; bf16_t* ACT; PG8_LAS unsigned char* xlds; int ff; const float* rs;
+    __device__ __forceinline__ void operator()(f32x4 (&acc)[2][2][4][2], const Unit& u, int wr, int wc, int fr, int fq) const {
         const int colg = 32 * wc + 8 * fq, ch0 = u.pn * HALF + colg, pmod = u.pm & 7;
-        f32x4 w0[2], w1[2], w2[2];
-#pragma unroll
-        for (int n = 0; n < 2; ++n) { w0[n] = *(const f32x4*)(cw + ch0 + 4 * n); w1[n] = *(const f32x4*)(cw + ff + ch0 + 4 * n); w2[n] = *(const f32x4*)(cw + 2 * ff + ch0 + 4 * n); }
-        f32x4 top[2], bot[2];
-#pragma unroll
-        for (int n = 0; n < 2; ++n) { top[n] = (f32x4){0.f, 0.f, 0.f, 0.f}; bot[n] = (f32x4){0.f, 0.f, 0.f, 0.f}; }
-        if (wr == 0 && fr == 0 && pmod != 0) { const u32x4 v = *(const u32x4*)(GH + (size_t)(2 * u.pm) * (2 * ff) + u.pn * BM + colg); top[0] = bf_lo4(v); top[1] = bf_hi4(v); }
-        if (wr == 1 && fr == 15 && pmod != 7) { const u32x4 v = *(const u32x4*)(GH + (size_t)(2 * (u.pm + 1) + 1) * (2 * ff) + u.pn * BM + colg); bot[0] = bf_lo4(v); bot[1] = bf_hi4(v); }
+        { float rr[2][4];
+#pragma unroll
+            for (int ai = 0; ai < 2; ++ai)
+#pragma unroll
+                for (int m = 0; m < 4; ++m) rr[ai][m] = rs[u.pm * BM + ai * HALF + wr * 64 + m * 16 + fr];
+#pragma unroll
+            for (int ai = 0; ai < 2; ++ai)
+#pragma unroll
+                for (int m = 0; m < 4; ++m)
+#pragma unroll
+                    for (int bj = 0; bj < 2; ++bj)
+#pragma unroll
+                        for (int n = 0; n < 2; ++n) acc[ai][bj][m][n] = acc[ai][bj][m][n] * rr[ai][m]; }
+        u32x4 topv = (u32x4){0u, 0u, 0u, 0u}, botv = (u32x4){0u, 0u, 0u, 0u}; float rtop = 0.f, rbot = 0.f;
+        if (wr == 0 && fr == 0 && pmod != 0) { topv = *(const u32x4*)(GH + (size_t)(2 * u.pm) * (2 * ff) + u.pn * BM + colg); rtop = rs[u.pm * BM - 1]; }
+        if (wr == 1 && fr == 15 && pmod != 7) { botv = *(const u32x4*)(GH + (size_t)(2 * (u.pm + 1) + 1) * (2 * ff) + u.pn * BM + colg); rbot = rs[u.pm * BM + BM]; }
         PG8_LAS float* XF = (PG8_LAS float*)xlds; PG8_LAS float* XL = XF + 4 * HALF;
         if (fr == 0) {
 #pragma unroll
@@ -164,24 +173,27 @@
             f32x4 pr[2], nx[2];
 #pragma unroll
             for (int n = 0; n < 2; ++n) {
-                pr[n] = (k == 0) ? top[n] : *(const PG8_LAS f32x4*)(XL + (k - 1) * HALF + colg + 4 * n);
-                nx[n] = (k == 3) ? bot[n] : *(const PG8_LAS f32x4*)(XF + ((k + 1) & 3) * HALF + colg + 4 * n);
-            }
-#pragma unroll
-            for (int m = 0; m < 4; ++m) {
-                f32x4 o[2];
-#pragma unroll
-                for (int n = 0; n < 2; ++n)
+                pr[n] = (k == 0) ? (n == 0 ? bf_lo4(topv) : bf_hi4(topv)) * rtop : *(const PG8_LAS f32x4*)(XL + (k - 1) * HALF + colg + 4 * n);
+                nx[n] = (k == 3) ? (n == 0 ? bf_lo4(botv) : bf_hi4(botv)) * rbot : *(const PG8_LAS f32x4*)(XF + ((k + 1) & 3) * HALF + colg + 4 * n);
+            }
+#pragma unroll
+            for (int n = 0; n < 2; ++n) {
+                const f32x4 w0 = *(const f32x4*)(cw + ch0 + 4 * n), w1 = *(const f32x4*)(cw + ff + ch0 + 4 * n), w2 = *(const f32x4*)(cw + 2 * ff + ch0 + 4 * n);
+#pragma unroll
+                for (int m = 0; m < 4; ++m) {
+                    f32x4 o;
 #pragma unroll
                     for (int e = 0; e < 4; ++e) {
                         const float g = acc[ai][0][m][n][e];
                         const float oldp = (m == 0) ? pr[n][e] : dpp_ror1(acc[ai][0][m > 0 ? m - 1 : 0][n][e]);
                         const float oldn = (m == 3) ? nx[n][e] : dpp_ror15(acc[ai][0][m < 3 ? m + 1 : 3][n][e]);
                         const float P = dpp_shr1(oldp, g), N = dpp_shl1(oldn, g);
-                        const float z = w0[n][e] * P + w1[n][e] * g + w2[n][e] * N;
-                        o[n][e] = z * __builtin_amdgcn_rcpf(1.0f + __builtin_amdgcn_exp2f(z * -1.4426950408889634f)) * acc[ai][1][m][n][e];
+                        const float z = w0[e] * P + w1[e] * g + w2[e] * N;
+                        o[e] = z * __builtin_amdgcn_rcpf(1.0f + __builtin_amdgcn_exp2f(z * -1.4426950408889634f)) * acc[ai][1][m][n][e];
                     }
-                *(u32x4*)(ACT + (size_t)(u.pm * BM + ai * HALF + wr * 64 + m * 16 + fr) * ff + ch0) = pack8(o[0], o[1]);
+                    u32x2 w; w.x = cvt_pk_bf16(o[0], o[1]); w.y = cvt_pk_bf16(o[2], o[3]);
+                    *(u32x2*)(ACT + (size_t)(u.pm * BM + ai * HALF + wr * 64 + m * 16 + fr) * ff + ch0 + 4 * n) = w;
+                }
             }
         }
     }
@@ -323,6 +335,7 @@
 constexpr size_t WS_WQKV = 0, WS_WO = 3 * MiB, WS_WIN = 5 * MiB, WS_WOUT = 11 * MiB, WS_WGU = 13 * MiB  , WS_WD = 35 * MiB  ;
 constexpr size_t WS_ROPE = 46 * MiB;
 constexpr size_t WS_CTL = 46 * MiB + 768 * 1024;
+constexpr size_t WS_RS = 46 * MiB + 832 * 1024;
 constexpr size_t WS_XNB = 47 * MiB;
 constexpr size_t WS_GH = 48 * MiB;
 constexpr size_t WS_XN = 52 * MiB;
@@ -506,45 +519,57 @@
 }
 }
 
-__device__ __forceinline__ void row_pass(const float* rin, const bf16* y, const float* gpost, const float* gnext, float* rout, bf16* xn, bf16* xnb) {
+template <bool FIRST, bool LAST>
+__device__ __forceinline__ void seam_pass(const float* xin, bf16* hb, const bf16* y, const float* gpost, float* outp, float* rs, bf16* xnb) {
     int tid_ = threadIdx.x; asm volatile("" : "+v"(tid_)); const int lane = tid_ & 63, wave = __builtin_amdgcn_readfirstlane(tid_ >> 6);
     const int gw = blockIdx.x * NWAVES + wave, NGW = gridDim.x * NWAVES;
-    for (int row = gw; row < MTOK; row += NGW) {
-        const size_t off = (size_t)row * DM + 4 * lane;
-        f32x4 yv[4], hv[4]; float ss = 0.f;
-#pragma unroll
-        for (int j = 0; j < 4; ++j) { const u32x2 w = *(const u32x2*)(y + off + 256 * j);
-            yv[j] = (f32x4){__uint_as_float(w.x << 16), __uint_as_float(w.x & 0xffff0000u), __uint_as_float(w.y << 16), __uint_as_float(w.y & 0xffff0000u)};
-            ss += (yv[j][0] * yv[j][0] + yv[j][1] * yv[j][1]) + (yv[j][2] * yv[j][2] + yv[j][3] * yv[j][3]); }
-        const float rstd = 1.0f / sqrtf(wave_sum(ss) * (1.0f / DM) + RMS_EPS);
-        float s2 = 0.f;
-#pragma unroll
-        for (int j = 0; j < 4; ++j) { const f32x4 g = *(const f32x4*)(gpost + 4 * lane + 256 * j), r = *(const f32x4*)(rin + off + 256 * j);
-            hv[j] = r + (yv[j] * rstd) * g; *(f32x4*)(rout + off + 256 * j) = hv[j];
-            s2 += (hv[j][0] * hv[j][0] + hv[j][1] * hv[j][1]) + (hv[j][2] * hv[j][2] + hv[j][3] * hv[j][3]); }
-        if (gnext) {
-            const float rstd2 = 1.0f / sqrtf(wave_sum(s2) * (1.0f / DM) + RMS_EPS);
-#pragma unroll
-            for (int j = 0; j < 4; ++j) { const f32x4 g = *(const f32x4*)(gnext + 4 * lane + 256 * j); const f32x4 v = (hv[j] * rstd2) * g;
-                u32x2 w; w.x = pk2(v[0], v[1]); w.y = pk2(v[2], v[3]); *(u32x2*)(xn + off + 256 * j) = w;
-                const int rl = row & 255;
-                if (rl == 255 && row + 1 < MTOK) *(u32x2*)(xnb + (size_t)(2 * ((row + 1) >> 8)) * DM + 4 * lane + 256 * j) = w;
-                if (rl == 0) *(u32x2*)(xnb + (size_t)(2 * (row >> 8) + 1) * DM + 4 * lane + 256 * j) = w; }
-        }
-    }
-}
-__device__ __forceinline__ void norm_rows(const float* x, const float* g, bf16* xn) {
+    f32x4 g[4];
+#pragma unroll
+    for (int j = 0; j < 4; ++j) g[j] = *(const f32x4*)(gpost + 4 * lane + 256 * j);
+    for (int row0 = 2 * gw; row0 < MTOK; row0 += 2 * NGW) {
+        f32x4 yv[2][4], hv[2][4];
+#pragma unroll
+        for (int q = 0; q < 2; ++q) { const size_t off = (size_t)(row0 + q) * DM + 4 * lane;
+#pragma unroll
+            for (int j = 0; j < 4; ++j) { const u32x2 w = *(const u32x2*)(y + off + 256 * j);
+                yv[q][j] = (f32x4){__uint_as_float(w.x << 16), __uint_as_float(w.x & 0xffff0000u), __uint_as_float(w.y << 16), __uint_as_float(w.y & 0xffff0000u)};
+                if (FIRST) hv[q][j] = *(const f32x4*)(xin + off + 256 * j);
+                else { const u32x2 hw = *(const u32x2*)(hb + off + 256 * j);
+                    hv[q][j] = (f32x4){__uint_as_float(hw.x << 16), __uint_as_float(hw.x & 0xffff0000u), __uint_as_float(hw.y << 16), __uint_as_float(hw.y & 0xffff0000u)}; } } }
+#pragma unroll
+        for (int q = 0; q < 2; ++q) { const int row = row0 + q; const size_t off = (size_t)row * DM + 4 * lane;
+            float ss = 0.f;
+#pragma unroll
+            for (int j = 0; j < 4; ++j) ss += (yv[q][j][0] * yv[q][j][0] + yv[q][j][1] * yv[q][j][1]) + (yv[q][j][2] * yv[q][j][2] + yv[q][j][3] * yv[q][j][3]);
+            const float a = 1.0f / sqrtf(wave_sum(ss) * (1.0f / DM) + RMS_EPS);
+            float s2 = 0.f;
+#pragma unroll
+            for (int j = 0; j < 4; ++j) { const f32x4 hn = hv[q][j] + (yv[q][j] * a) * g[j];
+                if (LAST) *(f32x4*)(outp + off + 256 * j) = hn;
+                else { u32x2 w; w.x = pk2(hn[0], hn[1]); w.y = pk2(hn[2], hn[3]); *(u32x2*)(hb + off + 256 * j) = w;
+                    s2 += (hn[0] * hn[0] + hn[1] * hn[1]) + (hn[2] * hn[2] + hn[3] * hn[3]);
+                    const int rl = row & 255;
+                    if (rl == 255 && row + 1 < MTOK) *(u32x2*)(xnb + (size_t)(2 * ((row + 1) >> 8)) * DM + 4 * lane + 256 * j) = w;
+                    if (rl == 0) *(u32x2*)(xnb + (size_t)(2 * (row >> 8) + 1) * DM + 4 * lane + 256 * j) = w; } }
+            if (!LAST) { const float r2 = 1.0f / sqrtf(wave_sum(s2) * (1.0f / DM) + RMS_EPS); if (lane == 0) rs[row] = r2; }
+        }
+    }
+}
+__device__ __forceinline__ void cast_rows(const float* x, bf16* hb, float* rs) {
     int tid_ = threadIdx.x; asm volatile("" : "+v"(tid_)); const int lane = tid_ & 63, wave = __builtin_amdgcn_readfirstlane(tid_ >> 6);
     const int gw = blockIdx.x * NWAVES + wave, NGW = gridDim.x * NWAVES;
-    for (int row = gw; row < MTOK; row += NGW) {
-        const size_t off = (size_t)row * DM + 4 * lane;
-        f32x4 v[4]; float ss = 0.f;
-#pragma unroll
-        for (int j = 0; j < 4; ++j) { v[j] = *(const f32x4*)(x + off + 256 * j); ss += (v[j][0] * v[j][0] + v[j][1] * v[j][1]) + (v[j][2] * v[j][2] + v[j][3] * v[j][3]); }
-        const float rstd = 1.0f / sqrtf(wave_sum(ss) * (1.0f / DM) + RMS_EPS);
-#pragma unroll
-        for (int j = 0; j < 4; ++j) { const f32x4 gg = *(const f32x4*)(g + 4 * lane + 256 * j); const f32x4 o = (v[j] * rstd) * gg;
-            u32x2 w; w.x = pk2(o[0], o[1]); w.y = pk2(o[2], o[3]); *(u32x2*)(xn + off + 256 * j) = w; }
+    for (int row0 = 2 * gw; row0 < MTOK; row0 += 2 * NGW) {
+        f32x4 v[2][4];
+#pragma unroll
+        for (int q = 0; q < 2; ++q)
+#pragma unroll
+            for (int j = 0; j < 4; ++j) v[q][j] = *(const f32x4*)(x + (size_t)(row0 + q) * DM + 4 * lane + 256 * j);
+#pragma unroll
+        for (int q = 0; q < 2; ++q) { const size_t off = (size_t)(row0 + q) * DM + 4 * lane; float ss = 0.f;
+#pragma unroll
+            for (int j = 0; j < 4; ++j) { ss += (v[q][j][0] * v[q][j][0] + v[q][j][1] * v[q][j][1]) + (v[q][j][2] * v[q][j][2] + v[q][j][3] * v[q][j][3]);
+                u32x2 w; w.x = pk2(v[q][j][0], v[q][j][1]); w.y = pk2(v[q][j][2], v[q][j][3]); *(u32x2*)(hb + off + 256 * j) = w; }
+            const float r = 1.0f / sqrtf(wave_sum(ss) * (1.0f / DM) + RMS_EPS); if (lane == 0) rs[row0 + q] = r; }
     }
 }
 
@@ -560,11 +585,11 @@
     if (mode == 3) { const int j = n >> 8, hsel = (n >> 7) & 1, i = n & 127; return hsel * FF + 128 * j + i; }
     return n;
 }
-__device__ __forceinline__ void transpose_item(const float* W, int K, int N, bf16* WT, int mode, LAS float* scr, int item, int lane) {
+__device__ __forceinline__ void transpose_item(const float* W, int K, int N, bf16* WT, int mode, const float* gain, LAS float* scr, int item, int lane) {
     const int nblk = N / 32, kb = item / nblk, nb = item % nblk, k0 = 64 * kb, n0 = 32 * nb;
     const int src = map_col(mode, n0 + (lane & 31));
 #pragma unroll 8
-    for (int i = 0; i < 32; ++i) { const int kk = 2 * i + (lane >> 5); scr[kk * 33 + (lane & 31)] = W[(size_t)(k0 + kk) * N + src]; }
+    for (int i = 0; i < 32; ++i) { const int kk = 2 * i + (lane >> 5); scr[kk * 33 + (lane & 31)] = W[(size_t)(k0 + kk) * N + src] * (gain ? gain[k0 + kk] : 1.0f); }
     asm volatile("s_waitcnt lgkmcnt(0)" ::: "memory");
     const int c = lane & 7;
 #pragma unroll
@@ -590,6 +615,10 @@
 #define PHASES 0xffff
 #endif
 #define PH(k) ((PHASES >> (k)) & 1)
+#ifndef DUP_MASK
+#define DUP_MASK 0
+#endif
+#define REP(k) for (int rep_ = 0; rep_ < 1 + ((DUP_MASK >> (k)) & 1); ++rep_)
 struct Args { const float* in[12]; float* out; unsigned char* ws; };
 
 typedef const Args __attribute__((address_space(4)))* ArgsP;
@@ -600,7 +629,7 @@
     const float* ffn_cw = ap_->in[10]; const float* w_dn = ap_->in[11]; float* out = ap_->out; \
     bf16* Wqkv_t = (bf16*)(ws + WS_WQKV); bf16* Wo_t = (bf16*)(ws + WS_WO); bf16* Win_t = (bf16*)(ws + WS_WIN); bf16* Wout_t = (bf16*)(ws + WS_WOUT); \
     bf16* Wgu_t = (bf16*)(ws + WS_WGU); bf16* Wd_t = (bf16*)(ws + WS_WD); float* rcos = (float*)(ws + WS_ROPE); float* rsin = rcos + SEQ * 32; \
-    bf16* XN = (bf16*)(ws + WS_XN); bf16* XNB = (bf16*)(ws + WS_XNB); bf16* GH = (bf16*)(ws + WS_GH); (void)XNB; (void)GH; bf16* Y = (bf16*)(ws + WS_Y); bf16* ACT = (bf16*)(ws + WS_ACT); \
+    float* RS = (float*)(ws + WS_RS); (void)RS; bf16* XN = (bf16*)(ws + WS_XN); bf16* XNB = (bf16*)(ws + WS_XNB); bf16* GH = (bf16*)(ws + WS_GH); (void)XNB; (void)GH; bf16* Y = (bf16*)(ws + WS_Y); bf16* ACT = (bf16*)(ws + WS_ACT); \
     bf16* QB = (bf16*)(ws + WS_Q); bf16* KB = (bf16*)(ws + WS_K); bf16* VT = (bf16*)(ws + WS_VT); bf16* PB = (bf16*)(ws + WS_P); bf16* Y2 = (bf16*)(ws + WS_Y2); \
     (void)x; (void)positions; (void)w_qkv; (void)sink; (void)w_o; (void)w_in; (void)conv_w; (void)w_out; (void)gains; (void)w_gu; (void)ffn_cw; (void)w_dn; (void)out; \
     (void)Wqkv_t; (void)Wo_t; (void)Win_t; (void)Wout_t; (void)Wgu_t; (void)Wd_t; (void)rcos; (void)rsin; (void)XN; (void)Y; (void)ACT; (void)QB; (void)KB; (void)VT; (void)PB; (void)Y2; \
@@ -615,7 +644,7 @@
     if (blockIdx.x == 0) { unsigned* ctl = (unsigned*)(args.ws + WS_CTL); for (int i = threadIdx.x; i < BAR_WORDS; i += NWAVES * 64) ctl[i] = 0u; }
     __syncthreads();
 
-    if (PH(0)) {
+    REP(0) if (PH(0)) {
         PTRS;
         int tid_ = threadIdx.x; asm volatile("" : "+v"(tid_)); const int tid = tid_, lane = tid & 63, wave = __builtin_amdgcn_readfirstlane(tid >> 6);
         LAS float* scr = (LAS float*)(lds + wave * 16384);
@@ -624,91 +653,99 @@
         constexpr int NITEMS = I_QKV + I_O + I_IN + I_OUT + 2 * I_GU + 2 * I_D;
         for (int it = gw; it < NITEMS; it += NGW) {
             int r = it;
-            if (r < I_QKV) { transpose_item(w_qkv, DM, NQKV, Wqkv_t, 1, scr, r, lane); continue; } r -= I_QKV;
-            if (r < I_O) { transpose_item(w_o, DM, DM, Wo_t, 0, scr, r, lane); continue; } r -= I_O;
-            if (r < I_IN) { transpose_item(w_in, DM, 3 * DM, Win_t, 2, scr, r, lane); continue; } r -= I_IN;
-            if (r < I_OUT) { transpose_item(w_out, DM, DM, Wout_t, 0, scr, r, lane); continue; } r -= I_OUT;
-            if (r < I_GU) { transpose_item(w_gu, DM, 2 * FF, Wgu_t, 3, scr, r, lane); continue; } r -= I_GU;
-            if (r < I_GU) { transpose_item(w_gu + (size_t)DM * 2 * FF, DM, 2 * FF, Wgu_t + (size_t)2 * FF * DM, 3, scr, r, lane); continue; } r -= I_GU;
-            if (r < I_D) { transpose_item(w_dn, FF, DM, Wd_t, 0, scr, r, lane); continue; } r -= I_D;
-            transpose_item(w_dn + (size_t)FF * DM, FF, DM, Wd_t + (size_t)DM * FF, 0, scr, r, lane);
+            if (r < I_QKV) { transpose_item(w_qkv, DM, NQKV, Wqkv_t, 1, gains, scr, r, lane); continue; } r -= I_QKV;
+            if (r < I_O) { transpose_item(w_o, DM, DM, Wo_t, 0, nullptr, scr, r, lane); continue; } r -= I_O;
+            if (r < I_IN) { transpose_item(w_in, DM, 3 * DM, Win_t, 2, gains + 4 * DM, scr, r, lane); continue; } r -= I_IN;
+            if (r < I_OUT) { transpose_item(w_out, DM, DM, Wout_t, 0, nullptr, scr, r, lane); continue; } r -= I_OUT;
+            if (r < I_GU) { transpose_item(w_gu, DM, 2 * FF, Wgu_t, 3, gains + 2 * DM, scr, r, lane); continue; } r -= I_GU;
+            if (r < I_GU) { transpose_item(w_gu + (size_t)DM * 2 * FF, DM, 2 * FF, Wgu_t + (size_t)2 * FF * DM, 3, gains + 6 * DM, scr, r, lane); continue; } r -= I_GU;
+            if (r < I_D) { transpose_item(w_dn, FF, DM, Wd_t, 0, nullptr, scr, r, lane); continue; } r -= I_D;
+            transpose_item(w_dn + (size_t)FF * DM, FF, DM, Wd_t + (size_t)DM * FF, 0, nullptr, scr, r, lane);
         }
         for (int e = blockIdx.x * (NWAVES * 64) + tid; e < SEQ * 32; e += G * NWAVES * 64) {
             const int s = e >> 5, i = e & 31; const float ang = (float)positions[s] * INV_FREQ[i];
             float c, sn; sincos_f64(ang, c, sn); rcos[e] = c; rsin[e] = sn;
         }
-        norm_rows(x, gains, XN);
+        cast_rows(x, XN, RS);
     }
     grid.sync();
     if (threadIdx.x == 0) (void)xb_add(&((unsigned*)(args.ws + WS_CTL))[XB_XCNT(xb_xcc_id())], 1u);
-    if (PH(1)) {
+    REP(1) if (PH(1)) {
         PTRS;
         pg8::Gemm g{XN, Wqkv_t, MTOK, 1280, DM, Wqkv_t + (size_t)1280 * DM, XN}; pg8::StaticOrder S; S.init(MTOK, 1280, G, (int)blockIdx.x, MTOK / 256);
-        pg8::EpiQKV E{QB, (long)((WS_K - WS_Q) / 2), (long)((WS_VT - WS_Q) / 2), rcos, rsin, 0.125f * LOG2E, MTOK};
+        pg8::EpiQKV E{QB, (long)((WS_K - WS_Q) / 2), (long)((WS_VT - WS_Q) / 2), rcos, rsin, RS, 0.125f * LOG2E, MTOK};
         pg8::gemm_phase<pg8::EpiQKV, pg8::StaticOrder, true, true>(lds, g, S, E);
     }
     SYNC();
     if (PH(2)) { PTRS; att::attn_phase(lds, QB, KB, VT, sink); }
     SYNC();
-    if (PH(3)) {
+    REP(3) if (PH(3)) {
         PTRS;
         pg8::Gemm g{QB, Wo_t, MTOK, DM, DM, nullptr, nullptr}; pg8::StaticOrder S; S.init(MTOK, DM, G, (int)blockIdx.x);
         pg8::EpiStore E{Y, DM};
         pg8::gemm_phase<pg8::EpiStore, pg8::StaticOrder, true, true>(lds, g, S, E);
     }
     SYNC();
-    if (PH(4)) { PTRS; row_pass(x, Y, gains + 1 * DM, gains + 2 * DM, out, XN, XNB); }
+    REP(4) if (PH(4)) { PTRS; seam_pass<true, false>(x, XN, Y, gains + 1 * DM, nullptr, RS, XNB); }
     SYNC();
 #pragma unroll 1
     for (int layer = 0; layer < 2; ++layer) {
         if (PH(5) && layer == 1) {
-            if (PH(7)) {
+            REP(7) if (PH(7)) {
                 PTRS;
                 pg8::Gemm g{XN, Win_t, MTOK, 2048, DM, nullptr, nullptr}; pg8::StaticOrder S; S.init(MTOK, 2048, G, (int)blockIdx.x);
-                pg8::EpiCX E{PB};
+                pg8::EpiCX E{PB, RS};
                 pg8::gemm_phase<pg8::EpiCX, pg8::StaticOrder, true, true>(lds, g, S, E);
             }
             SYNC();
-            if (PH(8)) {
+            REP(8) if (PH(8)) {
                 PTRS;
                 pg8::Gemm g{XN, Win_t + (size_t)2048 * DM, MTOK, DM, DM, nullptr, nullptr}; pg8::StaticOrder S; S.init(MTOK, DM, G, (int)blockIdx.x);
-                pg8::EpiConv<0> E{PB, conv_w, Y2, DM};
+                pg8::EpiConv<0> E{PB, conv_w, Y2, DM, RS};
                 pg8::gemm_phase<pg8::EpiConv<0>, pg8::StaticOrder, true, true>(lds, g, S, E);
             }
             SYNC();
-            if (PH(9)) {
+            REP(9) if (PH(9)) {
                 PTRS;
                 pg8::Gemm g{Y2, Wout_t, MTOK, DM, DM, nullptr, nullptr}; pg8::StaticOrder S; S.init(MTOK, DM, G, (int)blockIdx.x);
                 pg8::EpiStore E{Y, DM};
                 pg8::gemm_phase<pg8::EpiStore, pg8::StaticOrder, true, true>(lds, g, S, E);
             }
             SYNC();
-            { PTRS; row_pass(out, Y, gains + 5 * DM, gains + 6 * DM, out, XN, XNB); }
+            { PTRS; seam_pass<false, false>(nullptr, XN, Y, gains + 5 * DM, nullptr, RS, XNB); }
             SYNC();
         }
         if (!PH(6)) continue;
-        if (PH(10)) {
+        REP(10) if (PH(10)) {
             PTRS; const bf16* Wg = Wgu_t + (size_t)layer * 2 * FF * DM;
             pg8::Gemm g{XNB, Wg, 256, 2 * FF, DM, nullptr, nullptr}; pg8::StaticOrder S; S.init(256, 2 * FF, G, (int)blockIdx.x);
             pg8::EpiStore E{GH, 2 * FF};
             pg8::gemm_phase<pg8::EpiStore, pg8::StaticOrder, true, true>(lds, g, S, E);
         }
         SYNC();
-        if (PH(11)) {
+        REP(11) if (PH(11)) {
             PTRS; const bf16* Wg = Wgu_t + (size_t)layer * 2 * FF * DM;
             pg8::Gemm g{XN, Wg, MTOK, 2 * FF, DM, nullptr, nullptr}; pg8::StaticOrder S; S.init(MTOK, 2 * FF, G, (int)blockIdx.x);
-            pg8::EpiGU E{GH, ffn_cw + (size_t)layer * 3 * FF, ACT, lds + LDS_XCH, FF};
+            pg8::EpiGU E{GH, ffn_cw + (size_t)layer * 3 * FF, ACT, lds + LDS_XCH, FF, RS};
             pg8::gemm_phase<pg8::EpiGU, pg8::StaticOrder, true, true>(lds, g, S, E);
         }
         SYNC();
-        if (PH(12)) {
+#ifdef PROBE_PLAINUP
+        if (layer == 0) {
+            PTRS; const bf16* Wg = Wgu_t + (size_t)layer * 2 * FF * DM;
+            pg8::Gemm g{XN, Wg, MTOK, 2 * FF, DM, nullptr, nullptr}; pg8::StaticOrder S; S.init(MTOK, 2 * FF, G, (int)blockIdx.x);
+            pg8::EpiStore E{(bf16*)(ws + WS_END), DM};
+            pg8::gemm_phase<pg8::EpiStore, pg8::StaticOrder, true, true>(lds, g, S, E);
+        }
+#endif
+        REP(12) if (PH(12)) {
             PTRS; const bf16* Wd = Wd_t + (size_t)layer * DM * FF;
             pg8::Gemm g{ACT, Wd, MTOK, DM, FF, nullptr, nullptr}; pg8::StaticOrder S; S.init(MTOK, DM, G, (int)blockIdx.x);
             pg8::EpiStore E{Y, DM};
             pg8::gemm_phase<pg8::EpiStore, pg8::StaticOrder, true, true>(lds, g, S, E);
         }
         SYNC();
-        { PTRS; row_pass(out, Y, gains + (layer * 4 + 3) * DM, layer == 0 ? gains + 4 * DM : nullptr, out, XN, XNB); }
+        { PTRS; if (layer == 0) seam_pass<false, false>(nullptr, XN, Y, gains + 3 * DM, nullptr, RS, XNB); else seam_pass<false, true>(nullptr, XN, Y, gains + 7 * DM, out, nullptr, nullptr); }
         if (layer == 0) SYNC();
     }
 }
```
